# Optimization experiments

Hardware: AMD Instinct MI355X
Metric: run time of the kernel (lower is better)

## Reference

```python
import math
import jax, jax.numpy as jnp
from jax import lax

D_MODEL = 2048
BATCH = 2
SEQ = 4096
DEPTH = 2

GRID_W = 64
CTX_LEN = 256
D_FF = 5504
N_MOD = 9
CHUNK = 128
A_WIDTH = 1024
A_GROUPS = 8
A_GROUP_DIM = A_WIDTH // A_GROUPS
B_WIDTH = 1024
B_HEAD_DIM = 64
B_HEADS = B_WIDTH // B_HEAD_DIM
DECAY_LORA = 96
ICL_LORA = 96
GATE_LORA = 256
C_HEADS = 8
C_HEAD_DIM = 64
C_WIDTH = C_HEADS * 2 * C_HEAD_DIM
BRANCH_W = 1024
N_BRANCH = 3
PROJ_SIZES = (A_WIDTH, A_WIDTH, 3 * B_WIDTH, GATE_LORA, 2 * DECAY_LORA, 2 * ICL_LORA, 3 * C_WIDTH, N_BRANCH * D_MODEL)
PROJ_W = sum(PROJ_SIZES)
ROPE_BASE = 10000.0
ROPE_AXIS_DIM = C_HEAD_DIM // 2
Q_BLOCK = 128
NORM_EPS = 1e-6
LN_X_EPS = 64e-5


def rms_norm(x, g, eps=NORM_EPS):
    x32 = x.astype(jnp.float32)
    y = x32 * lax.rsqrt(jnp.mean(x32 * x32, axis=-1, keepdims=True) + eps)
    return (y * g.astype(jnp.float32)).astype(x.dtype)


def modulate(h, shift, scale):
    return h * (1 + scale) + shift


def swiglu(h, w_in, w_out):
    gate, up = jnp.split(h @ w_in, 2, axis=-1)
    return (jax.nn.silu(gate) * up) @ w_out


def split_proj(p):
    out, start = [], 0
    for n in PROJ_SIZES:
        out.append(p[..., start:start + n])
        start += n
    return out


def conv3_centered(x, w):
    xp = jnp.pad(x, ((0, 0), (1, 1), (0, 0)))
    return xp[:, :-2] * w[0] + xp[:, 1:-1] * w[1] + xp[:, 2:] * w[2]


def rope_tables(n_tokens, dtype):
    rows = n_tokens // GRID_W
    row = jnp.repeat(jnp.arange(rows), GRID_W).astype(jnp.float32)
    col = jnp.tile(jnp.arange(GRID_W), rows).astype(jnp.float32)
    inv = 1.0 / (ROPE_BASE ** (jnp.arange(0, ROPE_AXIS_DIM, 2, dtype=jnp.float32) / ROPE_AXIS_DIM))
    ar, ac = row[:, None] * inv, col[:, None] * inv
    return tuple(t[:, None, None, :].astype(dtype) for t in (jnp.cos(ar), jnp.sin(ar), jnp.cos(ac), jnp.sin(ac)))


def _rotate(x, cos, sin):
    x1, x2 = jnp.split(x, 2, axis=-1)
    return jnp.concatenate([x1 * cos - x2 * sin, x2 * cos + x1 * sin], axis=-1)


def rope_2d(x, tabs):
    cr, sr, cc, sc = tabs
    return jnp.concatenate([_rotate(x[..., :ROPE_AXIS_DIM], cr, sr), _rotate(x[..., ROPE_AXIS_DIM:], cc, sc)], axis=-1)


def gmlp_branch(pu, pv, v_norm, ws, bs):
    bn, t, _ = pu.shape
    u = jax.nn.gelu(pu)
    v = rms_norm(jax.nn.gelu(pv).reshape(bn, t, A_GROUPS, A_GROUP_DIM), v_norm.reshape(A_GROUPS, A_GROUP_DIM))
    v = v.reshape(bn, t // CHUNK, CHUNK, A_GROUPS, A_GROUP_DIM)
    sv = jnp.einsum('gpq,bnqgc->bnpgc', ws, v) + bs.T[:, :, None]
    return u * sv.reshape(bn, t, A_WIDTH)


def rwkv_prep(p_rkv, p_w, p_a, conv_w, w0, w_up, a0, a_up, k_k, k_a):
    r, k, v = jnp.split(conv3_centered(p_rkv, conv_w), 3, axis=-1)
    bn, t, _ = r.shape
    f32 = jnp.float32
    heads = lambda z: z.astype(f32).reshape(z.shape[:-1] + (B_HEADS, B_HEAD_DIM))
    w_lo = w0 + jnp.einsum('btdr,drc->btdc', jnp.tanh(p_w.reshape(bn, t, 2, DECAY_LORA)), w_up)
    decay = jnp.exp(-jnp.exp(-jax.nn.softplus(-w_lo.astype(f32)) - 0.5))
    a = jax.nn.sigmoid((a0 + jnp.einsum('btdr,drc->btdc', p_a.reshape(bn, t, 2, ICL_LORA), a_up)).astype(f32))
    kk = heads(k * k_k)
    kk = kk * lax.rsqrt(jnp.sum(kk * kk, axis=-1, keepdims=True) + 1e-12)
    k_dir = k.astype(f32)[:, :, None, :] * (1 + (a - 1) * k_a.astype(f32))
    return (heads(r), heads(k_dir), heads(v), kk, heads(decay), heads(a))


def wkv7_scan(s0, decay, k, v, kk, a, r, reverse):
    seqs = (decay, k, v, kk, kk * a) + ((r,) if r is not None else ())
    xs = tuple(jnp.moveaxis(z, 1, 0) for z in seqs)

    def step(s, inp):
        w_t, k_t, v_t, kk_t, b_t = inp[:5]
        sa = jnp.einsum('bhvk,bhk->bhv', s, kk_t)
        s = s * w_t[:, :, None, :] - sa[..., None] * b_t[:, :, None, :] + v_t[..., None] * k_t[:, :, None, :]
        if r is None:
            return s, None
        return s, jnp.einsum('bhvk,bhk->bhv', s, inp[5])

    s, ys = lax.scan(step, s0, xs, reverse=reverse)
    return s, (None if r is None else jnp.moveaxis(ys, 0, 1))


def rwkv_bidirectional(prep_l, prep_c, ctx_out):
    r_l, kd_l, v_l, kk_l, dec_l, a_l = prep_l
    r_c, kd_c, v_c, kk_c, dec_c, a_c = prep_c
    s0 = jnp.zeros((r_l.shape[0], B_HEADS, B_HEAD_DIM, B_HEAD_DIM), jnp.float32)
    o_l, o_c = None, None
    for d in (0, 1):
        rev = d == 1
        s_c, yc_d = wkv7_scan(s0, dec_c[:, :, d], kd_c[:, :, d], v_c, kk_c, a_c[:, :, d], r_c if ctx_out else None, rev)
        _, yl_d = wkv7_scan(s_c, dec_l[:, :, d], kd_l[:, :, d], v_l, kk_l, a_l[:, :, d], r_l, rev)
        o_l = yl_d if o_l is None else o_l + yl_d
        if ctx_out:
            o_c = yc_d if o_c is None else o_c + yc_d
    return o_l, o_c


def rwkv_out(y, prep, p_g, g_up, ln_g, ln_b, r_k, out_dtype):
    r, k_dir, v = prep[0], prep[1], prep[2]
    mu = jnp.mean(y, axis=-1, keepdims=True)
    var = jnp.mean(jnp.square(y - mu), axis=-1, keepdims=True)
    y = (y - mu) * lax.rsqrt(var + LN_X_EPS) * ln_g.reshape(B_HEADS, B_HEAD_DIM) + ln_b.reshape(B_HEADS, B_HEAD_DIM)
    k_bar = 0.5 * (k_dir[:, :, 0] + k_dir[:, :, 1])
    y = y + jnp.sum(r * k_bar * r_k, axis=-1, keepdims=True) * v
    g = jax.nn.sigmoid(p_g) @ g_up
    bn, t = y.shape[:2]
    return y.reshape(bn, t, B_WIDTH).astype(out_dtype) * g


def diff_heads(p):
    q, k, v = jnp.split(p, 3, axis=-1)
    bn, t, _ = p.shape
    return (q.reshape(bn, t, C_HEADS, 2, C_HEAD_DIM), k.reshape(bn, t, C_HEADS, 2, C_HEAD_DIM),
            v.reshape(bn, t, C_HEADS, 2 * C_HEAD_DIM))


def diff_attn(q, k, v, lam):
    s = jnp.einsum('bqhjd,bkhjd->bhjqk', q, k).astype(jnp.float32) * (C_HEAD_DIM ** -0.5)
    p = jax.nn.softmax(s, axis=-1)
    attn = p[:, :, 0] - lam * p[:, :, 1]
    return jnp.einsum('bhqk,bkhe->bqhe', attn.astype(v.dtype), v)


def diff_post(o, subln, lam_init):
    return (rms_norm(o, subln) * (1.0 - lam_init)).reshape(o.shape[0], o.shape[1], C_WIDTH)


def gated_merge(ys, p_gate, b_gate, w_branch, w_out):
    gates = jnp.split(p_gate, N_BRANCH, axis=-1)
    z = jax.nn.sigmoid(gates[0] + b_gate[0]) * (ys[0] @ w_branch[0])
    for i in range(1, N_BRANCH):
        z = z + jax.nn.sigmoid(gates[i] + b_gate[i]) * (ys[i] @ w_branch[i])
    return z @ w_out


def token_mixer(h, hc, lp, lam_init, tabs, ctx_out):
    pl = split_proj(h @ lp['w_in'])
    pc = split_proj(hc @ lp['w_in'])
    ya = gmlp_branch(pl[0], pl[1], lp['gm_v_norm'], lp['gm_ws'], lp['gm_bs'])
    rw_args = (lp['rw_conv'], lp['rw_w0'], lp['rw_w_up'], lp['rw_a0'], lp['rw_a_up'], lp['rw_k_k'], lp['rw_k_a'])
    prep_l = rwkv_prep(pl[2], pl[4], pl[5], *rw_args)
    prep_c = rwkv_prep(pc[2], pc[4], pc[5], *rw_args)
    o_l, o_c = rwkv_bidirectional(prep_l, prep_c, ctx_out)
    out_args = (lp['rw_g_up'], lp['rw_ln_g'], lp['rw_ln_b'], lp['rw_r_k'])
    yb = rwkv_out(o_l, prep_l, pl[3], *out_args, h.dtype)
    lam_v = lp['da_lam'].astype(jnp.float32)
    lam = jnp.exp(jnp.sum(lam_v[0] * lam_v[1])) - jnp.exp(jnp.sum(lam_v[2] * lam_v[3])) + lam_init
    ql, kl, vl = diff_heads(pl[6])
    ql = rope_2d(rms_norm(ql, lp['da_q_norm']), tabs)
    kl = rope_2d(rms_norm(kl, lp['da_k_norm']), tabs)
    qc_raw, kc_raw, vc = diff_heads(pc[6])
    kc = rms_norm(kc_raw, lp['da_k_norm'])
    k_all = jnp.concatenate([kl, kc], axis=1)
    v_all = jnp.concatenate([vl, vc], axis=1)
    bn, t = h.shape[0], h.shape[1]
    nb = t // Q_BLOCK
    qb = jnp.moveaxis(ql.reshape(bn, nb, Q_BLOCK, C_HEADS, 2, C_HEAD_DIM), 1, 0)
    ob = lax.map(lambda qq: diff_attn(qq, k_all, v_all, lam), qb)
    o = jnp.moveaxis(ob, 0, 1).reshape(bn, t, C_HEADS, 2 * C_HEAD_DIM)
    yc = diff_post(o, lp['da_subln'], lam_init)
    y = gated_merge([ya, yb, yc], pl[7], lp['b_gate'], lp['w_branch'], lp['w_out'])
    if not ctx_out:
        return y, None
    ya_c = gmlp_branch(pc[0], pc[1], lp['gm_v_norm'], lp['gm_ws'], lp['gm_bs'])
    yb_c = rwkv_out(o_c, prep_c, pc[3], *out_args, hc.dtype)
    qc = rms_norm(qc_raw, lp['da_q_norm'])
    yc_c = diff_post(diff_attn(qc, kc, vc, lam), lp['da_subln'], lam_init)
    y_ctx = gated_merge([ya_c, yb_c, yc_c], pc[7], lp['b_gate'], lp['w_branch'], lp['w_out'])
    return y, y_ctx


def layer_forward(x, xc, mod, modc, lp, lam_init, tabs, last):
    ada = lambda m, j: m[..., j:j + 1, :]

    def half_ffn(z, m, i, w):
        hn = modulate(rms_norm(z, lp['norm_g'][i]), ada(m, 3 * i), ada(m, 3 * i + 1))
        return z + 0.5 * ada(m, 3 * i + 2) * swiglu(hn, lp['ffn_w_in'][w], lp['ffn_w_out'][w])

    x = half_ffn(x, mod, 0, 0)
    xc = half_ffn(xc, modc, 0, 0)
    h = modulate(rms_norm(x, lp['norm_g'][1]), ada(mod, 3), ada(mod, 4))
    hc = modulate(rms_norm(xc, lp['norm_g'][1]), ada(modc, 3), ada(modc, 4))
    y, yc = token_mixer(h, hc, lp, lam_init, tabs, ctx_out=not last)
    x = x + ada(mod, 5) * y
    x = half_ffn(x, mod, 2, 1)
    if not last:
        xc = xc + ada(modc, 5) * yc
        xc = half_ffn(xc, modc, 2, 1)
    return x, xc


def setup_inputs(seed: int = 0) -> dict:
    key = jax.random.key(seed)
    ks = jax.random.split(key, 32)
    nrm = lambda k, shape, s: jax.random.normal(k, shape, jnp.float32) * s
    L = DEPTH
    return {
        'x': nrm(ks[0], (BATCH, SEQ, D_MODEL), 1.0),
        'c': nrm(ks[1], (BATCH, D_MODEL), 1.0),
        'ctx': nrm(ks[2], (BATCH, CTX_LEN, D_MODEL), 1.0),
        'c_ctx': nrm(ks[3], (D_MODEL,), 1.0),
        'w_ada': nrm(ks[4], (L, D_MODEL, N_MOD * D_MODEL), 0.5 * D_MODEL ** -0.5),
        'b_ada': nrm(ks[5], (L, N_MOD * D_MODEL), 0.02),
        'norm_g': 1.0 + nrm(ks[6], (L, 3, D_MODEL), 0.02),
        'ffn_w_in': nrm(ks[7], (L, 2, D_MODEL, 2 * D_FF), D_MODEL ** -0.5),
        'ffn_w_out': nrm(ks[8], (L, 2, D_FF, D_MODEL), D_FF ** -0.5),
        'w_in': nrm(ks[9], (L, D_MODEL, PROJ_W), D_MODEL ** -0.5),
        'gm_v_norm': 1.0 + nrm(ks[10], (L, A_WIDTH), 0.02),
        'gm_ws': nrm(ks[11], (L, A_GROUPS, CHUNK, CHUNK), CHUNK ** -0.5),
        'gm_bs': 1.0 + nrm(ks[12], (L, A_GROUPS, CHUNK), 0.02),
        'rw_conv': nrm(ks[13], (L, 3, 3 * B_WIDTH), 0.3).at[:, 1].add(1.0),
        'rw_w0': nrm(ks[14], (L, 2, B_WIDTH), 0.5),
        'rw_w_up': nrm(ks[15], (L, 2, DECAY_LORA, B_WIDTH), DECAY_LORA ** -0.5),
        'rw_a0': nrm(ks[16], (L, 2, B_WIDTH), 0.5),
        'rw_a_up': nrm(ks[17], (L, 2, ICL_LORA, B_WIDTH), ICL_LORA ** -0.5),
        'rw_g_up': nrm(ks[18], (L, GATE_LORA, B_WIDTH), GATE_LORA ** -0.5),
        'rw_k_k': 1.0 + nrm(ks[19], (L, B_WIDTH), 0.1),
        'rw_k_a': 1.0 + nrm(ks[20], (L, B_WIDTH), 0.1),
        'rw_r_k': nrm(ks[21], (L, B_HEADS, B_HEAD_DIM), 0.1),
        'rw_ln_g': 1.0 + nrm(ks[22], (L, B_WIDTH), 0.02),
        'rw_ln_b': nrm(ks[23], (L, B_WIDTH), 0.02),
        'da_q_norm': 1.0 + nrm(ks[24], (L, C_HEAD_DIM), 0.02),
        'da_k_norm': 1.0 + nrm(ks[25], (L, C_HEAD_DIM), 0.02),
        'da_lam': nrm(ks[26], (L, 4, C_HEAD_DIM), 0.1),
        'da_subln': 1.0 + nrm(ks[27], (L, 2 * C_HEAD_DIM), 0.02),
        'w_branch': nrm(ks[28], (L, N_BRANCH, BRANCH_W, D_MODEL), BRANCH_W ** -0.5),
        'b_gate': nrm(ks[29], (L, N_BRANCH, D_MODEL), 0.02),
        'w_out': nrm(ks[30], (L, D_MODEL, D_MODEL), D_MODEL ** -0.5),
    }


def reference(x, c, ctx, c_ctx, w_ada, b_ada, norm_g, ffn_w_in, ffn_w_out, w_in, gm_v_norm, gm_ws, gm_bs,
              rw_conv, rw_w0, rw_w_up, rw_a0, rw_a_up, rw_g_up, rw_k_k, rw_k_a, rw_r_k, rw_ln_g, rw_ln_b,
              da_q_norm, da_k_norm, da_lam, da_subln, w_branch, b_gate, w_out):
    tabs = rope_tables(x.shape[1], x.dtype)
    xc = ctx
    for l in range(DEPTH):
        lp = dict(norm_g=norm_g[l], ffn_w_in=ffn_w_in[l], ffn_w_out=ffn_w_out[l], w_in=w_in[l],
                  gm_v_norm=gm_v_norm[l], gm_ws=gm_ws[l], gm_bs=gm_bs[l], rw_conv=rw_conv[l],
                  rw_w0=rw_w0[l], rw_w_up=rw_w_up[l], rw_a0=rw_a0[l], rw_a_up=rw_a_up[l], rw_g_up=rw_g_up[l],
                  rw_k_k=rw_k_k[l], rw_k_a=rw_k_a[l], rw_r_k=rw_r_k[l], rw_ln_g=rw_ln_g[l], rw_ln_b=rw_ln_b[l],
                  da_q_norm=da_q_norm[l], da_k_norm=da_k_norm[l], da_lam=da_lam[l], da_subln=da_subln[l],
                  w_branch=w_branch[l], b_gate=b_gate[l], w_out=w_out[l])
        mod = (jax.nn.silu(c) @ w_ada[l] + b_ada[l]).reshape(c.shape[0], N_MOD, D_MODEL)
        modc = (jax.nn.silu(c_ctx) @ w_ada[l] + b_ada[l]).reshape(N_MOD, D_MODEL)
        lam_init = 0.8 - 0.6 * math.exp(-0.3 * l)
        x, xc = layer_forward(x, xc, mod, modc, lp, lam_init, tabs, last=(l == DEPTH - 1))
    return x
```

## Files before the change

kernel.hip:

```cpp
#include <hip/hip_runtime.h>
#include <cstdio>
#include <cstdint>
namespace pg8 {
#define PG8_LAS __attribute__((address_space(3)))
typedef unsigned short bf16_t;
typedef short bf16x8 __attribute__((ext_vector_type(8)));
typedef float f32x4 __attribute__((ext_vector_type(4)));
typedef unsigned u32x4 __attribute__((ext_vector_type(4)));
constexpr int BM = 256, BK = 64, HALF = 128, HTB = HALF * BK * 2  , STAGE_BYTES = 8 * HTB, NXCD = 8, WGM = 8;

__host__ __device__ __forceinline__ int lds_byte(int r, int c) { const int st = (r >> 4) * 2 + (c >> 5), rr = r & 15, cc = c & 31, ob = rr * 64 + cc * 2; return st * 1024 + (ob ^ (((ob >> 9) & 1) << 5)); }
__host__ __device__ __forceinline__ void stage_rc(int b, int& R, int& C) { const int st = b / 1024, sb = b % 1024, swz = sb ^ (((sb >> 9) & 1) << 5); R = (st >> 1) * 16 + swz / 64; C = (st & 1) * 32 + (swz % 64) / 2; }
__host__ __device__ __forceinline__ int perm32(int rho) { const int n = rho >> 4, i = rho & 15; return 8 * (i >> 2) + 4 * n + (i & 3); }

struct Unit { int pm, pn, ks, kn, aux; };
struct Gemm { const bf16_t* A; const bf16_t* Bt; int M, N, K; };

struct StaticOrder {
    int nM, nN, nwg, G, c;
    __host__ __device__ void init(int M, int N, int G_, int c_) { nM = M / BM; nN = N / BM; nwg = nM * nN; G = G_; c = c_; }
    __host__ __device__ bool next(int i, Unit& u) const {
        const long L = (long)i * G + c; if (L >= nwg) return false;
        int wgid = (int)L; { const int q = nwg / NXCD, r = nwg % NXCD, xcd = wgid % NXCD, off = wgid / NXCD; wgid = (xcd < r ? xcd * (q + 1) : r * (q + 1) + (xcd - r) * q) + off; }
        const int nig = WGM * nN, gid = wgid / nig, fm = gid * WGM, gsz = (nM - fm) < WGM ? (nM - fm) : WGM;
        u.pm = fm + ((wgid % nig) % gsz); u.pn = (wgid % nig) / gsz; u.ks = 0; u.kn = 0; u.aux = 0; return true;
    }
    __device__ __forceinline__ void a_ready(const Unit&) const {}
    __device__ __forceinline__ void done(const Unit&) const {}
};

__device__ __forceinline__ unsigned cvt_pk_bf16(float lo, float hi) { unsigned r; asm volatile("v_cvt_pk_bf16_f32 %0, %1, %2" : "=v"(r) : "v"(lo), "v"(hi)); return r; }
typedef float f32x2 __attribute__((ext_vector_type(2)));
typedef unsigned u32x2 __attribute__((ext_vector_type(2)));
__device__ __forceinline__ float fsigmoid(float x) { return __builtin_amdgcn_rcpf(1.f + __expf(-x)); }
__device__ __forceinline__ float bflo(unsigned w) { return __builtin_bit_cast(float, w << 16); }
__device__ __forceinline__ float bfhi(unsigned w) { return __builtin_bit_cast(float, w & 0xffff0000u); }

struct EpiSwiglu {
    static constexpr bool PERM = true, AFTER_DRAIN = false;
    bf16_t* H; int ldh;
    __device__ __forceinline__ void operator()(const f32x4 (&acc)[2][2][4][2], const Unit& u, int wr, int wc, int fr, int fq) const {
        const int col0 = u.pn * HALF + wc * 32 + 8 * fq, row0 = u.pm * BM + wr * 64 + fr;
#pragma unroll
        for (int ai = 0; ai < 2; ++ai)
#pragma unroll
            for (int m = 0; m < 4; ++m) {
                const f32x4 g0 = acc[ai][0][m][0], g1 = acc[ai][0][m][1], u0 = acc[ai][1][m][0], u1 = acc[ai][1][m][1];
                float o[8];
#pragma unroll
                for (int e = 0; e < 4; ++e) { o[e] = g0[e] * fsigmoid(g0[e]) * u0[e]; o[4 + e] = g1[e] * fsigmoid(g1[e]) * u1[e]; }
                u32x4 w; w.x = cvt_pk_bf16(o[0], o[1]); w.y = cvt_pk_bf16(o[2], o[3]); w.z = cvt_pk_bf16(o[4], o[5]); w.w = cvt_pk_bf16(o[6], o[7]);
                *(u32x4*)(H + (size_t)(row0 + ai * HALF + m * 16) * ldh + col0) = w;
            }
    }
};

struct EpiResid {
    static constexpr bool PERM = true, AFTER_DRAIN = false;
    const float* xin; long din; float* out; long dout; const float* gvec; int gstride; float scale; int nlat_tiles, tiles_per_set; bf16_t* part; int nctx_rows;
    __device__ __forceinline__ void operator()(const f32x4 (&acc)[2][2][4][2], const Unit& u, int wr, int wc, int fr, int fq) const {
        const bool isctx = u.pm >= nlat_tiles;
        const int set = isctx ? 2 : (u.pm / tiles_per_set);
        const float* gv = gvec + (size_t)set * gstride;
        const int colb = u.pn * BM + wc * 32 + 8 * fq;
        const long rbase = (long)(u.pm * BM + wr * 64 + fr) * 2048 + colb;
        const float* xi = xin + rbase + (isctx ? din : 0L); float* xo = out + rbase + (isctx ? dout : 0L);
        f32x4 gg[2][2];
#pragma unroll
        for (int bj = 0; bj < 2; ++bj)
#pragma unroll
            for (int n = 0; n < 2; ++n) gg[bj][n] = *(const f32x4*)(gv + colb + bj * HALF + 4 * n) * scale;
        if (u.kn != 0) {
            bf16_t* pp = part + ((size_t)u.aux * (size_t)nctx_rows + (size_t)((u.pm - nlat_tiles) * BM + wr * 64 + fr)) * 2048 + colb;
#pragma unroll
            for (int ai = 0; ai < 2; ++ai)
#pragma unroll
                for (int m = 0; m < 4; ++m)
#pragma unroll
                    for (int bj = 0; bj < 2; ++bj) { const f32x4 v0 = gg[bj][0] * acc[ai][bj][m][0], v1 = gg[bj][1] * acc[ai][bj][m][1];
                        u32x4 w; w.x = cvt_pk_bf16(v0[0], v0[1]); w.y = cvt_pk_bf16(v0[2], v0[3]); w.z = cvt_pk_bf16(v1[0], v1[1]); w.w = cvt_pk_bf16(v1[2], v1[3]);
                        *(u32x4*)(pp + (size_t)(ai * HALF + m * 16) * 2048 + bj * HALF) = w; }
            return;
        }
#pragma unroll
        for (int ai = 0; ai < 2; ++ai) {
            f32x4 xv[4][2][2];
#pragma unroll
            for (int m = 0; m < 4; ++m)
#pragma unroll
                for (int bj = 0; bj < 2; ++bj)
#pragma unroll
                    for (int n = 0; n < 2; ++n) xv[m][bj][n] = *(const f32x4*)(xi + (size_t)(ai * HALF + m * 16) * 2048 + bj * HALF + 4 * n);
#pragma unroll
            for (int m = 0; m < 4; ++m)
#pragma unroll
                for (int bj = 0; bj < 2; ++bj)
#pragma unroll
                    for (int n = 0; n < 2; ++n) *(f32x4*)(xo + (size_t)(ai * HALF + m * 16) * 2048 + bj * HALF + 4 * n) = xv[m][bj][n] + gg[bj][n] * acc[ai][bj][m][n];
        }
    }
};
struct SplitCtxOrder {
    int G, c, nlat_tiles, nctx_tiles, nsplit, ntk;
    __device__ __forceinline__ bool next(int i, Unit& u) const {
        const int e = i * G + c, nl = nlat_tiles * 8;
        if (e < nl) { u.pm = e >> 3; u.pn = e & 7; u.ks = 0; u.kn = 0; u.aux = 0; return true; }
        const int f = e - nl; if (f >= nctx_tiles * 8 * nsplit) return false;
        const int sp = f % nsplit, t = f / nsplit, np = ntk >> 1, p0 = sp * np / nsplit, p1 = (sp + 1) * np / nsplit;
        u.pm = nlat_tiles + (t >> 3); u.pn = t & 7; u.ks = 2 * p0; u.kn = 2 * (p1 - p0); u.aux = sp; return true;
    }
    __device__ __forceinline__ void a_ready(const Unit&) const {}
    __device__ __forceinline__ void done(const Unit&) const {}
};
struct LoraOrder : StaticOrder {
    __device__ __forceinline__ bool next(int i, Unit& u) const {
        if (!StaticOrder::next(i, u)) return false;
        const int sec = u.pn >> 2; int k4 = 4; asm volatile("" : "+s"(k4));
        u.ks = sec == 0 ? 0 : (sec <= 2 ? 4 : 8); u.kn = k4; return true;
    }
};

__device__ __forceinline__ float ftanh_e(float x) { return 1.f - 2.f * __builtin_amdgcn_rcpf(__expf(2.f * x) + 1.f); }
__device__ __forceinline__ float gelu_e(float x) { return 0.5f * x * (1.f + ftanh_e(0.7978845608f * (x + 0.044715f * x * x * x))); }
struct EpiProj {
    static constexpr bool PERM = true, AFTER_DRAIN = false;
    bf16_t* P; int ldp; bf16_t* ACT; bf16_t* QK; const float* qn; const float* kn; const float* rope; int nlat_rows, tseq;
    __device__ __forceinline__ void operator()(const f32x4 (&acc)[2][2][4][2], const Unit& u, int wr, int wc, int fr, int fq) const {
        const int pn = u.pn, row0 = u.pm * BM + wr * 64 + fr;
        if (pn >= 23 && pn <= 30) {
            const bool isq = pn <= 26; const int gi = (pn - 23) * 4 + wc;
            const float* gain = isq ? qn : kn;
            f32x4 gg[2][2];
#pragma unroll
            for (int bj = 0; bj < 2; ++bj)
#pragma unroll
                for (int n = 0; n < 2; ++n) gg[bj][n] = *(const f32x4*)(gain + bj * 32 + n * 16 + 4 * fq);
            const float qs = isq ? 0.18033688011112042f : 1.f;
#pragma unroll
            for (int ai = 0; ai < 2; ++ai)
#pragma unroll
                for (int m = 0; m < 4; ++m) {
                    const int row = row0 + ai * HALF + m * 16;
                    f32x4 x[2][2]; float ss = 0.f;
#pragma unroll
                    for (int bj = 0; bj < 2; ++bj)
#pragma unroll
                        for (int n = 0; n < 2; ++n) { x[bj][n] = acc[ai][bj][m][n]; ss += (x[bj][n][0] * x[bj][n][0] + x[bj][n][1] * x[bj][n][1]) + (x[bj][n][2] * x[bj][n][2] + x[bj][n][3] * x[bj][n][3]); }
                    ss += __shfl_xor(ss, 16); ss += __shfl_xor(ss, 32);
                    const float rinv = __builtin_amdgcn_rsqf(ss * (1.f / 64.f) + 1e-6f);
#pragma unroll
                    for (int bj = 0; bj < 2; ++bj)
#pragma unroll
                        for (int n = 0; n < 2; ++n) x[bj][n] = x[bj][n] * rinv * gg[bj][n];
                    if (row < nlat_rows) { const int t = row & (tseq - 1);
#pragma unroll
                        for (int bj = 0; bj < 2; ++bj) { const int p = bj == 0 ? (t >> 6) : (t & 63);
                            const f32x4 cs0 = *(const f32x4*)(rope + (p * 16 + 4 * fq) * 2), cs1 = *(const f32x4*)(rope + (p * 16 + 4 * fq) * 2 + 4);
                            const f32x4 c = {cs0[0], cs0[2], cs1[0], cs1[2]}, s = {cs0[1], cs0[3], cs1[1], cs1[3]};
                            const f32x4 a = x[bj][0], b2 = x[bj][1];
                            x[bj][0] = a * c - b2 * s; x[bj][1] = b2 * c + a * s; } }
                    bf16_t* dst = QK + (size_t)row * 2048 + gi * 64 + 8 * fq;
#pragma unroll
                    for (int bj = 0; bj < 2; ++bj) { const f32x4 v0 = x[bj][0] * qs, v1 = x[bj][1] * qs;
                        u32x4 w; w.x = cvt_pk_bf16(v0[0], v0[1]); w.y = cvt_pk_bf16(v0[2], v0[3]); w.z = cvt_pk_bf16(v1[0], v1[1]); w.w = cvt_pk_bf16(v1[2], v1[3]);
                        *(u32x4*)(dst + bj * 32) = w; }
                }
            return;
        }
        if (pn >= 20 && pn <= 22) {
#pragma unroll
            for (int bj = 0; bj < 2; ++bj) {
                const int cc = bj * HALF + wc * 32 + 8 * fq;
                int dcol, fn;
                if (pn == 20) { dcol = cc; fn = 1; }
                else if (pn == 21) { if (cc < 96) { dcol = 256 + cc; fn = 2; } else if (cc < 192) { dcol = 384 + (cc - 96); fn = 2; } else { dcol = 512 + (cc - 192); fn = 0; } }
                else { if (cc < 32) { dcol = 576 + cc; fn = 0; } else if (cc < 128) { dcol = 640 + (cc - 32); fn = 0; } else { dcol = -1; fn = 0; } }
                if (dcol < 0) continue;
#pragma unroll
                for (int ai = 0; ai < 2; ++ai)
#pragma unroll
                    for (int m = 0; m < 4; ++m) {
                        f32x4 v0 = acc[ai][bj][m][0], v1 = acc[ai][bj][m][1];
                        if (fn != 0) {
#pragma unroll
                            for (int e = 0; e < 4; ++e) { v0[e] = fn == 1 ? fsigmoid(v0[e]) : ftanh_e(v0[e]); v1[e] = fn == 1 ? fsigmoid(v1[e]) : ftanh_e(v1[e]); } }
                        u32x4 w; w.x = cvt_pk_bf16(v0[0], v0[1]); w.y = cvt_pk_bf16(v0[2], v0[3]); w.z = cvt_pk_bf16(v1[0], v1[1]); w.w = cvt_pk_bf16(v1[2], v1[3]);
                        *(u32x4*)(ACT + (size_t)(row0 + ai * HALF + m * 16) * 768 + dcol) = w;
                    }
            }
            return;
        }
        const bool dogelu = pn < 8;
        const int col0 = pn * BM + wc * 32 + 8 * fq;
#pragma unroll
        for (int ai = 0; ai < 2; ++ai)
#pragma unroll
            for (int m = 0; m < 4; ++m) {
                bf16_t* rowp = P + (size_t)(row0 + ai * HALF + m * 16) * ldp + col0;
#pragma unroll
                for (int bj = 0; bj < 2; ++bj) {
                    f32x4 v0 = acc[ai][bj][m][0], v1 = acc[ai][bj][m][1];
                    if (dogelu) {
#pragma unroll
                        for (int e = 0; e < 4; ++e) { v0[e] = gelu_e(v0[e]); v1[e] = gelu_e(v1[e]); } }
                    u32x4 w; w.x = cvt_pk_bf16(v0[0], v0[1]); w.y = cvt_pk_bf16(v0[2], v0[3]); w.z = cvt_pk_bf16(v1[0], v1[1]); w.w = cvt_pk_bf16(v1[2], v1[3]);
                    *(u32x4*)(rowp + bj * HALF) = w;
                }
            }
    }
};

struct EpiLora {
    static constexpr bool PERM = true, AFTER_DRAIN = false;
    bf16_t* LO; const float* w0; const float* a0;
    __device__ __forceinline__ void operator()(const f32x4 (&acc)[2][2][4][2], const Unit& u, int wr, int wc, int fr, int fq) const {
        const int sec = u.pn >> 2;
        const int col0 = u.pn * BM + wc * 32 + 8 * fq, row0 = u.pm * BM + wr * 64 + fr, c0 = col0 - sec * 1024;
        const float* bp = (sec <= 2 ? w0 + (sec <= 1 ? 0 : 1024) : a0 + (sec - 3) * 1024) + c0;
#pragma unroll
        for (int ai = 0; ai < 2; ++ai)
#pragma unroll
            for (int m = 0; m < 4; ++m) {
                bf16_t* rowp = LO + (size_t)(row0 + ai * HALF + m * 16) * 5120 + col0;
#pragma unroll
                for (int bj = 0; bj < 2; ++bj) {
                    f32x4 v[2];
#pragma unroll
                    for (int n = 0; n < 2; ++n) { v[n] = acc[ai][bj][m][n];
                        if (sec >= 1) { v[n] = v[n] + *(const f32x4*)(bp + bj * HALF + 4 * n);
#pragma unroll
                            for (int e = 0; e < 4; ++e) { const float s = fsigmoid(v[n][e]); v[n][e] = (sec <= 2) ? 0.8750356f * s : s; } } }
                    u32x4 w; w.x = cvt_pk_bf16(v[0][0], v[0][1]); w.y = cvt_pk_bf16(v[0][2], v[0][3]); w.z = cvt_pk_bf16(v[1][0], v[1][1]); w.w = cvt_pk_bf16(v[1][2], v[1][3]);
                    *(u32x4*)(rowp + bj * HALF) = w;
                }
                asm volatile("" ::: "memory");
            }
    }
};

struct EpiMerge {
    static constexpr bool PERM = true, AFTER_DRAIN = false;
    const bf16_t* pgate; int ldp;
    const float* bgate;
    float* ZF; bf16_t* Z; int mtiles;
    __device__ __forceinline__ void operator()(const f32x4 (&acc)[2][2][4][2], const Unit& u, int wr, int wc, int fr, int fq) const {
        const int br = u.pn >> 3, pn = u.pn & 7, pm = u.pm - mtiles * br;
        const int col0 = pn * BM + wc * 32 + 8 * fq, row0 = pm * BM + wr * 64 + fr;
        f32x4 bb[2][2];
#pragma unroll
        for (int bj = 0; bj < 2; ++bj)
#pragma unroll
            for (int n = 0; n < 2; ++n) bb[bj][n] = *(const f32x4*)(bgate + br * 2048 + col0 + bj * HALF + 4 * n);
#pragma unroll
        for (int ai = 0; ai < 2; ++ai)
#pragma unroll
            for (int mp = 0; mp < 2; ++mp) {
                u32x4 pg[2][2]; f32x4 zf[2][2][2];
#pragma unroll
                for (int mm = 0; mm < 2; ++mm)
#pragma unroll
                    for (int bj = 0; bj < 2; ++bj) { const size_t row = (size_t)(row0 + ai * HALF + (2 * mp + mm) * 16);
                        pg[mm][bj] = *(const u32x4*)(pgate + row * ldp + br * 2048 + col0 + bj * HALF);
                        if (br >= 1) { zf[mm][bj][0] = *(const f32x4*)(ZF + row * 2048 + col0 + bj * HALF); zf[mm][bj][1] = *(const f32x4*)(ZF + row * 2048 + col0 + bj * HALF + 4); } }
#pragma unroll
                for (int mm = 0; mm < 2; ++mm)
#pragma unroll
                    for (int bj = 0; bj < 2; ++bj) { const int m = 2 * mp + mm; const size_t row = (size_t)(row0 + ai * HALF + m * 16); const u32x4 q = pg[mm][bj];
                        f32x4 g0, g1;
                        g0[0] = bflo(q.x); g0[1] = bfhi(q.x); g0[2] = bflo(q.y); g0[3] = bfhi(q.y); g1[0] = bflo(q.z); g1[1] = bfhi(q.z); g1[2] = bflo(q.w); g1[3] = bfhi(q.w);
                        g0 = g0 + bb[bj][0]; g1 = g1 + bb[bj][1];
                        f32x4 v0, v1;
#pragma unroll
                        for (int e = 0; e < 4; ++e) { v0[e] = fsigmoid(g0[e]) * acc[ai][bj][m][0][e]; v1[e] = fsigmoid(g1[e]) * acc[ai][bj][m][1][e]; }
                        float* zp = ZF + row * 2048 + col0 + bj * HALF;
                        if (br >= 1) { v0 = v0 + zf[mm][bj][0]; v1 = v1 + zf[mm][bj][1]; }
                        if (br <= 1) { *(f32x4*)zp = v0; *(f32x4*)(zp + 4) = v1; }
                        else { u32x4 w; w.x = cvt_pk_bf16(v0[0], v0[1]); w.y = cvt_pk_bf16(v0[2], v0[3]); w.z = cvt_pk_bf16(v1[0], v1[1]); w.w = cvt_pk_bf16(v1[2], v1[3]);
                            *(u32x4*)(Z + row * 2048 + col0 + bj * HALF) = w; } }
            }
    }
};
struct MergeOrder {
    int G, c, mtiles, mactive;
    __device__ __forceinline__ bool next(int i, Unit& u) const {
        const int t = (i / 3) * G + c, br = i % 3; if (t >= mactive * 8) return false;
        u.pm = (t >> 3) + mtiles * br; u.pn = (t & 7) + 8 * br; u.ks = 0; u.kn = 0; u.aux = 0; return true;
    }
    __device__ __forceinline__ void a_ready(const Unit&) const {}
    __device__ __forceinline__ void done(const Unit&) const {}
};

template <class Epi, class Sched, bool ALIGN_EPI = false, bool SP2 = false>
__device__ __forceinline__ void gemm_phase(PG8_LAS unsigned char* lds, const Gemm g, const Sched& S, const Epi& E) {
    const int tid = threadIdx.x, wid = __builtin_amdgcn_readfirstlane(tid >> 6), lane = tid & 63, wr = wid >> 2, wc = wid & 3, fr = lane & 15, fq = lane >> 4;
    const int K = g.K, nt = K / BK;
    unsigned voffA[2], voffB[2];
#pragma unroll
    for (int i = 0; i < 2; ++i) { int R, C; stage_rc(tid * 16 + i * 8192, R, C); const int Rb = Epi::PERM ? ((R & ~31) + perm32(R & 31)) : R;
        voffA[i] = (unsigned)(R * K + C) * 2u; voffB[i] = (unsigned)(Rb * K + C) * 2u; }
    const size_t kstep = (size_t)(BK * 2);
    const size_t hstep = (size_t)HALF * K * 2;
    const size_t tstep = 2 * hstep;
    const unsigned ldsw = (unsigned)wid * 1024u;
    const int aoff = lds_byte(wr * 64 + fr, fq * 8), boff = lds_byte(wc * 32 + fr, fq * 8);
#define PG8_SA(b, h) (((b) * 2 + (h)) * HTB)
#define PG8_SB(b, h) ((4 + (b) * 2 + (h)) * HTB)
#define PG8_STAGE(bufoff, gbase, voff) do { _Pragma("unroll") for (int _i = 0; _i < 2; ++_i) \
        __builtin_amdgcn_global_load_lds((const unsigned*)((const char*)(gbase) + (voff)[_i]), (PG8_LAS unsigned*)(lds + (bufoff) + ldsw + _i * 8192), 16, 0, 0); } while (0)
#define PG8_LDA(dst, b, h) do { _Pragma("unroll") for (int m = 0; m < 4; ++m) _Pragma("unroll") for (int k = 0; k < 2; ++k) dst[m][k] = *(const PG8_LAS bf16x8*)(lds + PG8_SA(b, h) + aoff + m * 2048 + k * 1024); } while (0)
#define PG8_LDB(dst, b, h) do { _Pragma("unroll") for (int n = 0; n < 2; ++n) _Pragma("unroll") for (int k = 0; k < 2; ++k) dst[n][k] = *(const PG8_LAS bf16x8*)(lds + PG8_SB(b, h) + boff + n * 2048 + k * 1024); } while (0)
#define PG8_MMA(ai, bj, At, Bt) do { __builtin_amdgcn_s_setprio(1); _Pragma("unroll") for (int m = 0; m < 4; ++m) _Pragma("unroll") for (int n = 0; n < 2; ++n) _Pragma("unroll") for (int k = 0; k < 2; ++k) \
        acc[ai][bj][m][n] = __builtin_amdgcn_mfma_f32_16x16x32_bf16(Bt[n][k], At[m][k], acc[ai][bj][m][n], 0, 0, 0); __builtin_amdgcn_s_setprio(0); } while (0)
#define PG8_WAIT_V(n) asm volatile("s_waitcnt vmcnt(" #n ")" ::: "memory")
#define PG8_WAIT_L(n) asm volatile("s_waitcnt lgkmcnt(" #n ")" ::: "memory")
#define PG8_BAR __builtin_amdgcn_s_barrier()
#define PG8_SCHED __builtin_amdgcn_sched_barrier(0)
    Unit cur, nxt; int ui = 0;
    if (!S.next(0, cur)) return;
    f32x4 acc[2][2][4][2];
#pragma unroll
    for (int a = 0; a < 2; ++a)
#pragma unroll
        for (int b = 0; b < 2; ++b)
#pragma unroll
            for (int m = 0; m < 4; ++m)
#pragma unroll
                for (int n = 0; n < 2; ++n) acc[a][b][m][n] = (f32x4){0.f, 0.f, 0.f, 0.f};
    bf16x8 At[4][2], B0[2][2], B1[2][2];
    const char* cA = (const char*)g.A + (size_t)cur.pm * tstep + (size_t)cur.ks * kstep; const char* cB = (const char*)g.Bt + (size_t)cur.pn * tstep + (size_t)cur.ks * kstep;
    int ntc = cur.kn ? cur.kn : nt;
    S.a_ready(cur);
    if constexpr (SP2) {
        PG8_STAGE(PG8_SB(0, 0), cB, voffB); PG8_STAGE(PG8_SB(0, 1), cB + hstep, voffB); PG8_STAGE(PG8_SA(0, 0), cA, voffA); PG8_STAGE(PG8_SA(0, 1), cA + hstep, voffA);
        if (wr == 1) PG8_BAR;
        PG8_WAIT_V(2); PG8_BAR;
        PG8_STAGE(PG8_SB(1, 0), cB + kstep, voffB); PG8_STAGE(PG8_SA(1, 0), cA + kstep, voffA); PG8_STAGE(PG8_SB(1, 1), cB + hstep + kstep, voffB);
        PG8_WAIT_V(6); PG8_BAR;
    } else {
        PG8_STAGE(PG8_SB(0, 0), cB, voffB); PG8_STAGE(PG8_SA(0, 0), cA, voffA); PG8_STAGE(PG8_SB(0, 1), cB + hstep, voffB); PG8_STAGE(PG8_SA(0, 1), cA + hstep, voffA);
        if (wr == 1) PG8_BAR;
        PG8_WAIT_V(4); PG8_BAR;
        PG8_STAGE(PG8_SB(1, 0), cB + kstep, voffB); PG8_STAGE(PG8_SA(1, 0), cA + kstep, voffA); PG8_STAGE(PG8_SB(1, 1), cB + hstep + kstep, voffB);
        PG8_WAIT_V(6); PG8_BAR;
    }
    for (;;) {
        const bool has_next = S.next(ui + 1, nxt);
        const char* nA = has_next ? (const char*)g.A + (size_t)nxt.pm * tstep + (size_t)nxt.ks * kstep : cA; const char* nB = has_next ? (const char*)g.Bt + (size_t)nxt.pn * tstep + (size_t)nxt.ks * kstep : cB;
        for (int t = 0; t < ntc; t += 2) {
            const bool last = (t == ntc - 2);
            const char* a1 = cA + (size_t)(t + 1) * kstep;
            const char* a2 = last ? nA : cA + (size_t)(t + 2) * kstep; const char* b2 = last ? nB : cB + (size_t)(t + 2) * kstep;
            const char* a3 = a2 + kstep; const char* b3 = b2 + kstep;
            if (last && has_next) S.a_ready(nxt);
            if constexpr (SP2) {
            PG8_LDB(B0, 0, 0); PG8_LDB(B1, 0, 1); PG8_SCHED; PG8_LDA(At, 0, 0); PG8_STAGE(PG8_SA(1, 1), a1 + hstep, voffA);
            PG8_WAIT_V(8); PG8_WAIT_L(0); PG8_BAR; PG8_MMA(0, 0, At, B0); PG8_MMA(0, 1, At, B1); PG8_BAR; PG8_SCHED;
            PG8_LDA(At, 0, 1); PG8_STAGE(PG8_SB(0, 0), b2, voffB); PG8_STAGE(PG8_SB(0, 1), b2 + hstep, voffB); PG8_STAGE(PG8_SA(0, 0), a2, voffA);
            PG8_WAIT_V(8); PG8_WAIT_L(0); PG8_BAR; PG8_MMA(1, 0, At, B0); PG8_MMA(1, 1, At, B1); PG8_BAR; PG8_SCHED;
            PG8_LDB(B0, 1, 0); PG8_LDB(B1, 1, 1); PG8_SCHED; PG8_LDA(At, 1, 0); PG8_STAGE(PG8_SA(0, 1), a2 + hstep, voffA);
            PG8_WAIT_V(8); PG8_WAIT_L(0); PG8_BAR; PG8_MMA(0, 0, At, B0); PG8_MMA(0, 1, At, B1); PG8_BAR; PG8_SCHED;
            PG8_LDA(At, 1, 1); PG8_STAGE(PG8_SB(1, 0), b3, voffB); PG8_STAGE(PG8_SB(1, 1), b3 + hstep, voffB); PG8_STAGE(PG8_SA(1, 0), a3, voffA);
            PG8_WAIT_V(8); PG8_WAIT_L(0); PG8_BAR; PG8_MMA(1, 0, At, B0); PG8_MMA(1, 1, At, B1); PG8_BAR; PG8_SCHED;
            } else {
            PG8_LDB(B0, 0, 0); PG8_SCHED; PG8_LDA(At, 0, 0); PG8_STAGE(PG8_SA(1, 1), a1 + hstep, voffA);
            PG8_WAIT_L(8); PG8_BAR; PG8_WAIT_L(0); PG8_MMA(0, 0, At, B0); PG8_BAR; PG8_SCHED;
            PG8_LDB(B1, 0, 1); PG8_STAGE(PG8_SB(0, 0), b2, voffB);
            PG8_BAR; PG8_WAIT_L(0); PG8_MMA(0, 1, At, B1); PG8_BAR;
            PG8_LDA(At, 0, 1); PG8_STAGE(PG8_SA(0, 0), a2, voffA);
            PG8_BAR; PG8_WAIT_L(0); PG8_MMA(1, 0, At, B0); PG8_BAR; PG8_SCHED;
            PG8_STAGE(PG8_SB(0, 1), b2 + hstep, voffB);
            PG8_WAIT_V(6); PG8_BAR; PG8_MMA(1, 1, At, B1); PG8_BAR;
            PG8_LDB(B0, 1, 0); PG8_SCHED; PG8_LDA(At, 1, 0); PG8_STAGE(PG8_SA(0, 1), a2 + hstep, voffA);
            PG8_WAIT_L(8); PG8_BAR; PG8_WAIT_L(0); PG8_MMA(0, 0, At, B0); PG8_BAR; PG8_SCHED;
            PG8_LDB(B1, 1, 1); PG8_STAGE(PG8_SB(1, 0), b3, voffB);
            PG8_BAR; PG8_WAIT_L(0); PG8_MMA(0, 1, At, B1); PG8_BAR;
            PG8_LDA(At, 1, 1); PG8_STAGE(PG8_SA(1, 0), a3, voffA);
            PG8_BAR; PG8_WAIT_L(0); PG8_MMA(1, 0, At, B0); PG8_BAR; PG8_SCHED;
            PG8_STAGE(PG8_SB(1, 1), b3 + hstep, voffB);
            PG8_WAIT_V(6); PG8_BAR; PG8_MMA(1, 1, At, B1); PG8_BAR;
            }
        }
        if constexpr (ALIGN_EPI) { if (wr == 0) PG8_BAR; }
        if constexpr (!Epi::AFTER_DRAIN) { E(acc, cur, wr, wc, fr, fq); S.done(cur); }
        if (!has_next) break;
#pragma unroll
        for (int a = 0; a < 2; ++a)
#pragma unroll
            for (int b = 0; b < 2; ++b)
#pragma unroll
                for (int m = 0; m < 4; ++m)
#pragma unroll
                    for (int n = 0; n < 2; ++n) acc[a][b][m][n] = (f32x4){0.f, 0.f, 0.f, 0.f};
        cur = nxt; cA = nA; cB = nB; ++ui; ntc = cur.kn ? cur.kn : nt;
        if constexpr (ALIGN_EPI) { if (wr == 1) PG8_BAR; }
    }
    PG8_WAIT_V(0);
    if constexpr (!ALIGN_EPI) { if (wr == 0) PG8_BAR; }
    PG8_BAR;
    if constexpr (Epi::AFTER_DRAIN) { E.fused(acc, cur, wr, wc, fr, fq, lds, wid, lane); S.done(cur); }
#undef PG8_SA
#undef PG8_SB
#undef PG8_STAGE
#undef PG8_LDA
#undef PG8_LDB
#undef PG8_MMA
#undef PG8_WAIT_V
#undef PG8_WAIT_L
#undef PG8_BAR
#undef PG8_SCHED
}
}

constexpr int NWAVES = 8, NTHR = NWAVES * 64;
constexpr int DM = 2048, FF = 5504, FF2 = 2 * FF, NLAT = 8192, NCTX = 512, MT = NLAT + NCTX, TSEQ = 4096, TCTX = 256;
constexpr int PROJ = 14976, PROJP = 15104;
constexpr int P_U = 0, P_V = 1024, P_RKV = 2048, P_G = 5120, P_W = 5376, P_A = 5568, P_QKV = 5760, P_GATE = 8832;
constexpr int P_V2 = 31 * 256, P_GATE2 = 35 * 256;
constexpr int ACTW = 768, LOW = 5120;
constexpr int NLAYER = 2, NMOD = 9;

constexpr size_t MiB = 1u << 20;
constexpr size_t al(size_t x) { return (x + MiB - 1) / MiB * MiB; }
constexpr size_t WS_CTL = 0, CTL_ZERO_BYTES = 1 * MiB;
constexpr size_t WS_MODS = 1 * MiB;
constexpr size_t WS_ROPE = WS_MODS + al((size_t)NLAYER * 3 * NMOD * DM * 4);
constexpr size_t WS_WF1 = WS_ROPE + MiB;
constexpr size_t SZ_WF1 = (size_t)FF2 * DM * 2;
constexpr size_t WS_WF2 = WS_WF1 + al(4 * SZ_WF1);
constexpr size_t SZ_WF2 = (size_t)DM * FF * 2;
constexpr size_t WS_WIN = WS_WF2 + al(4 * SZ_WF2);
constexpr size_t SZ_WIN = (size_t)PROJP * DM * 2;
constexpr size_t WS_WLO = WS_WIN + al(2 * SZ_WIN);
constexpr size_t SZ_WLO = (size_t)LOW * ACTW * 2;
constexpr size_t WS_WBR = WS_WLO + al(2 * SZ_WLO);
constexpr size_t SZ_WBR = (size_t)3 * DM * 1024 * 2;
constexpr size_t WS_WOUT = WS_WBR + al(2 * SZ_WBR);
constexpr size_t SZ_WOUT = (size_t)DM * DM * 2;
constexpr size_t WS_XS = WS_WOUT + al(2 * SZ_WOUT);
constexpr size_t WS_XN = WS_XS + al((size_t)MT * DM * 4);
constexpr size_t WS_P = WS_XN + al((size_t)MT * DM * 2);
constexpr size_t WS_R1 = WS_P + al((size_t)MT * PROJP * 2);
constexpr size_t WS_ACT = WS_R1 + al((size_t)MT * LOW * 4);
constexpr size_t WS_RKVK = WS_ACT + al((size_t)MT * ACTW * 2);
constexpr size_t WS_QK = WS_RKVK + al((size_t)MT * 4096 * 2);
constexpr size_t WS_YS = WS_QK + al((size_t)MT * DM * 2);
constexpr size_t WS_Y3 = WS_YS + al((size_t)2 * MT * 1024 * 4);
constexpr size_t WS_OJ = WS_Y3 + al((size_t)3 * MT * 1024 * 2);
constexpr size_t WS_PART = WS_OJ + al((size_t)2 * MT * 1024 * 4);
constexpr size_t WS_END = WS_PART + al((size_t)16 * NCTX * DM * 4);

constexpr int CW_TMO = 0, CW_CODE = 1, CW_BAR = 4096;

constexpr int RING_BYTES = 131072, LDSCTL_OFF = RING_BYTES, MISC_OFF = LDSCTL_OFF + 320, LDS_BYTES = 147456;

#define GAS __attribute__((address_space(1)))
#define LAS __attribute__((address_space(3)))
typedef unsigned short bf16;
typedef unsigned v4u __attribute__((ext_vector_type(4)));
typedef unsigned v2u __attribute__((ext_vector_type(2)));
typedef float f32x4 __attribute__((ext_vector_type(4)));
typedef short bf16x8 __attribute__((ext_vector_type(8)));
typedef GAS unsigned gu32;
#define RLX_AGENT __ATOMIC_RELAXED, __HIP_MEMORY_SCOPE_AGENT
__device__ __forceinline__ unsigned f2bf(float f) { unsigned u = __builtin_bit_cast(unsigned, f); return (u + 0x7fffu + ((u >> 16) & 1u)) >> 16; }
__device__ __forceinline__ unsigned pk2(float lo, float hi) { return f2bf(lo) | (f2bf(hi) << 16); }
__device__ __forceinline__ float bflo(unsigned w) { return __builtin_bit_cast(float, w << 16); }
__device__ __forceinline__ float bfhi(unsigned w) { return __builtin_bit_cast(float, w & 0xffff0000u); }
__device__ __forceinline__ float bf1(bf16 h) { return __builtin_bit_cast(float, (unsigned)h << 16); }
__device__ __forceinline__ void unpack8(const v4u w, float (&f)[8]) { f[0] = bflo(w.x); f[1] = bfhi(w.x); f[2] = bflo(w.y); f[3] = bfhi(w.y); f[4] = bflo(w.z); f[5] = bfhi(w.z); f[6] = bflo(w.w); f[7] = bfhi(w.w); }
__device__ __forceinline__ v4u pack8(const float (&f)[8]) { v4u w; w.x = pk2(f[0], f[1]); w.y = pk2(f[2], f[3]); w.z = pk2(f[4], f[5]); w.w = pk2(f[6], f[7]); return w; }
__device__ __forceinline__ float fsigm(float x) { return __builtin_amdgcn_rcpf(1.f + __expf(-x)); }
__device__ __forceinline__ float ftanh(float x) { return 1.f - 2.f * __builtin_amdgcn_rcpf(__expf(2.f * x) + 1.f); }
__device__ __forceinline__ float gelu_t(float x) { return 0.5f * x * (1.f + ftanh(0.7978845608f * (x + 0.044715f * x * x * x))); }
__device__ __forceinline__ float wave_sum(float v) {
#pragma unroll
    for (int o = 1; o < 64; o <<= 1) v += __shfl_xor(v, o);
    return v;
}
#define XB_TMO      128
#define XB_XCNT(j)  (256  + 64 * (j))
#define XB_XSUB(j)  (1280 + 64 * (j))
#define XB_XGEN(j)  (2304 + 64 * (j))
#define XB_TOP      3328
#define XB_TOPGEN   3392
#define XCD_BAR_WORDS 3456
#define XB_SPIN_CAP (1u << 18)

__device__ __forceinline__ unsigned xb_ld(unsigned* p)              { return __hip_atomic_load(p, __ATOMIC_RELAXED, __HIP_MEMORY_SCOPE_AGENT); }
__device__ __forceinline__ unsigned xb_add(unsigned* p, unsigned v) { return __hip_atomic_fetch_add(p, v, __ATOMIC_RELAXED, __HIP_MEMORY_SCOPE_AGENT); }
__device__ __forceinline__ unsigned xb_xcc_id() { return (unsigned)__builtin_amdgcn_s_getreg((3 << 11) | 20) & 0xFu; }
#define XB_SPIN(cond, bar) do { unsigned _sp = 0; while (cond) { __builtin_amdgcn_s_sleep(1); \
    if ((++_sp & 255u) == 0u) { if (xb_ld(&(bar)[XB_TMO])) break; if (_sp > XB_SPIN_CAP) { atomicAdd(&(bar)[XB_TMO], 1u); break; } } } } while (0)

struct XcdBarrier {
    unsigned* bar; unsigned x;
    volatile LAS unsigned* st;
};

__device__ __forceinline__ XcdBarrier xcd_barrier_post(unsigned* bar, volatile LAS unsigned* st) {
    XcdBarrier b; b.bar = bar; b.x = xb_xcc_id(); b.st = st;
    if (threadIdx.x == 0) (void)xb_add(&bar[XB_XCNT(b.x)], 1u);
    return b;
}
__device__ __forceinline__ void xcd_barrier_complete(unsigned* bar, unsigned x, unsigned& nloc, unsigned& nx) {
    const unsigned G = gridDim.x * gridDim.y * gridDim.z;
    unsigned sum, cnt, mine, sp = 0u;
    for (;;) {
        sum = 0u; cnt = 0u; mine = 0u;
#pragma unroll
        for (unsigned j = 0; j < 16; ++j) { const unsigned c = xb_ld(&bar[XB_XCNT(j)]); sum += c; cnt += (c > 0u) ? 1u : 0u; mine = (j == x) ? c : mine; }
        if (sum == G) break;
        __builtin_amdgcn_s_sleep(1);
        if ((++sp & 255u) == 0u) { if (xb_ld(&bar[XB_TMO])) break; if (sp > XB_SPIN_CAP) { atomicAdd(&bar[XB_TMO], 1u); break; } }
    }
    nloc = mine > 0u ? mine : 1u; nx = cnt > 0u ? cnt : 1u;
}

__device__ __forceinline__ void xcd_barrier(const XcdBarrier& b) {
    asm volatile("s_waitcnt vmcnt(0)" ::: "memory");
    __syncthreads();
    if (threadIdx.x == 0) {
        unsigned* bar = b.bar;
        __builtin_amdgcn_s_waitcnt(0);
        unsigned nloc = b.st[0], nx = b.st[1];
        if (nloc == 0u) { xcd_barrier_complete(bar, b.x, nloc, nx); b.st[0] = nloc; b.st[1] = nx; }
        const unsigned old = xb_add(&bar[XB_XSUB(b.x)], 1u);
        const unsigned gen = old / nloc;
        if (old + 1u == (gen + 1u) * nloc) {
            __builtin_amdgcn_fence(__ATOMIC_RELEASE, "agent");
            asm volatile("s_waitcnt vmcnt(0)" ::: "memory");
            const unsigned og = xb_add(&bar[XB_TOP], 1u);
            const unsigned tg = og / nx;
            if (og + 1u == (tg + 1u) * nx) xb_add(&bar[XB_TOPGEN], 1u);
            else XB_SPIN(xb_ld(&bar[XB_TOPGEN]) == tg, bar);
            __builtin_amdgcn_fence(__ATOMIC_ACQUIRE, "agent");
            xb_add(&bar[XB_XGEN(b.x)], 1u);
            asm volatile("s_waitcnt vmcnt(0)" ::: "memory");
        } else {
            XB_SPIN(xb_ld(&bar[XB_XGEN(b.x)]) == gen, bar);
            __builtin_amdgcn_fence(__ATOMIC_ACQUIRE, "agent");
            asm volatile("s_waitcnt vmcnt(0)" ::: "memory");
        }
    }
    __syncthreads();
}

struct Args { const float* in[31]; float* out; unsigned char* ws; int ph_lo, ph_hi; };
enum In { I_X = 0, I_C, I_CTX, I_CCTX, I_WADA, I_BADA, I_NORMG, I_FFNIN, I_FFNOUT, I_WIN, I_GMVN, I_GMWS, I_GMBS, I_CONV, I_W0, I_WUP, I_A0, I_AUP, I_GUP, I_KK, I_KA, I_RK, I_LNG, I_LNB,
          I_QN, I_KN, I_LAM, I_SUBLN, I_WBR, I_BGATE, I_WOUT };

__device__ __forceinline__ void ph_ada(const Args& a, int l, LAS unsigned char* lds, int tid, int vcu, int G) {
    LAS float* sc = (LAS float*)lds;
    LAS float* red = sc + 3 * 2048;
    const float* c = a.in[I_C]; const float* cc = a.in[I_CCTX];
    for (int i = tid; i < 3 * 2048; i += NTHR) { const float x = i < 4096 ? c[i] : cc[i - 4096]; sc[i] = x * fsigm(x); }
    __syncthreads();
    const int lane = tid & 63, wave = tid >> 6;
    float* mods = (float*)(a.ws + WS_MODS);
    for (int u = vcu; u < 288; u += G) {
        const int jc = u, j = jc * 64 + lane;
        const float* W = a.in[I_WADA] + (size_t)l * 2048 * 18432 + j;
        float s0 = 0.f, s1 = 0.f, s2 = 0.f;
        const int k0 = wave * 256;
#pragma unroll 16
        for (int k = 0; k < 256; ++k) { const float w = W[(size_t)(k0 + k) * 18432]; s0 += sc[k0 + k] * w; s1 += sc[2048 + k0 + k] * w; s2 += sc[4096 + k0 + k] * w; }
        red[(wave * 3 + 0) * 64 + lane] = s0; red[(wave * 3 + 1) * 64 + lane] = s1; red[(wave * 3 + 2) * 64 + lane] = s2;
        __syncthreads();
        if (wave < 3) { float s = a.in[I_BADA][(size_t)l * 18432 + j];
#pragma unroll
            for (int w8 = 0; w8 < 8; ++w8) s += red[(w8 * 3 + wave) * 64 + lane];
            mods[(size_t)(l * 3 + wave) * 18432 + j] = s; }
        __syncthreads();
    }
}
__device__ __forceinline__ void transpose_item(const float* W, int N, int sc0, bf16* WT, int Kd, int nd0, int k0, LAS float* scr, int lane, bool permq = false) {
    if (sc0 >= 0) {
#pragma unroll
        for (int i = 0; i < 32; ++i) { const int kk = 2 * i + (lane >> 5); scr[kk * 33 + (lane & 31)] = W[(size_t)(k0 + kk) * N + sc0 + (lane & 31)]; }
    } else {
#pragma unroll 8
        for (int i = 0; i < 32; ++i) { const int kk = 2 * i + (lane >> 5); scr[kk * 33 + (lane & 31)] = 0.f; }
    }
    asm volatile("s_waitcnt lgkmcnt(0)" ::: "memory");
    const int c = lane & 7;
#pragma unroll
    for (int j = 0; j < 4; ++j) { const int n = (lane >> 3) + 8 * j;
        const int ns = permq ? (((n & 7) < 4) ? 4 * (n >> 3) + (n & 7) : 16 + 4 * (n >> 3) + (n & 7) - 4) : n;
        const LAS float* s = scr + (8 * c) * 33 + ns;
        v4u o; o.x = pk2(s[0 * 33], s[1 * 33]); o.y = pk2(s[2 * 33], s[3 * 33]); o.z = pk2(s[4 * 33], s[5 * 33]); o.w = pk2(s[6 * 33], s[7 * 33]);
        *(GAS v4u*)(WT + (size_t)(nd0 + n) * Kd + k0 + 8 * c) = o; }
    asm volatile("s_waitcnt lgkmcnt(0)" ::: "memory");
}
__device__ __forceinline__ void ph_weights(const Args& a, int l, LAS unsigned char* lds, int tid, int vcu, int G) {
    const int lane = tid & 63, wave = tid >> 6;
    LAS float* scr = (LAS float*)(lds + wave * 16384);
    const int gw = vcu * NWAVES + wave, NGW = G * NWAVES;
    constexpr int I_F1 = 32 * (FF2 / 32), I_F2 = (FF / 64) * (DM / 32), I_IN = 32 * (PROJP / 32), I_BR = 16 * (DM / 32), I_WO = 32 * (DM / 32);
    constexpr int NITEMS = 2 * I_F1 + 2 * I_F2 + I_IN + 3 * I_BR + I_WO;
    unsigned char* ws = a.ws;
    for (int it = gw; it < NITEMS; it += NGW) {
        int r = it;
        if (r < 2 * I_F1) { const int mi = l * 2 + r / I_F1, q = r % I_F1, nb = q % (FF2 / 32), kb = q / (FF2 / 32), nd0 = 32 * nb, pn = nd0 >> 8, rr = nd0 & 255;
            const int sc0 = rr < 128 ? pn * 128 + rr : FF + pn * 128 + (rr - 128);
            transpose_item(a.in[I_FFNIN] + (size_t)mi * DM * FF2, FF2, sc0, (bf16*)(ws + WS_WF1 + (size_t)mi * SZ_WF1), DM, nd0, 64 * kb, scr, lane); continue; }
        r -= 2 * I_F1;
        if (r < 2 * I_F2) { const int mi = l * 2 + r / I_F2, q = r % I_F2, nb = q % (DM / 32), kb = q / (DM / 32);
            transpose_item(a.in[I_FFNOUT] + (size_t)mi * FF * DM, DM, 32 * nb, (bf16*)(ws + WS_WF2 + (size_t)mi * SZ_WF2), FF, 32 * nb, 64 * kb, scr, lane); continue; }
        r -= 2 * I_F2;
        if (r < I_IN) { const int mi = l, q = r, nb = q % (PROJP / 32), kb = q / (PROJP / 32), nd0 = 32 * nb, T = nd0 >> 8, cc = nd0 & 255;
            int sc0; bool pq = false;
            if (T <= 21) sc0 = nd0;
            else if (T == 22) sc0 = cc < 128 ? nd0 : -1;
            else if (T <= 30) { sc0 = P_QKV + ((T - 23) * 4 + ((cc >> 5) & 3)) * 64 + (cc >> 7) * 32; pq = true; }
            else if (T <= 34) sc0 = P_QKV + 2048 + (nd0 - 31 * 256);
            else sc0 = P_GATE + (nd0 - 35 * 256);
            transpose_item(a.in[I_WIN] + (size_t)mi * DM * PROJ, PROJ, sc0, (bf16*)(ws + WS_WIN + (size_t)mi * SZ_WIN), DM, nd0, 64 * kb, scr, lane, pq); continue; }
        r -= I_IN;
        if (r < 3 * I_BR) { const int mi = l * 3 + r / I_BR, q = r % I_BR, nb = q % (DM / 32), kb = q / (DM / 32);
            transpose_item(a.in[I_WBR] + (size_t)mi * 1024 * DM, DM, 32 * nb, (bf16*)(ws + WS_WBR + (size_t)mi * ((size_t)DM * 1024 * 2)), 1024, 32 * nb, 64 * kb, scr, lane); continue; }
        r -= 3 * I_BR;
        { const int mi = l, q = r, nb = q % (DM / 32), kb = q / (DM / 32);
            transpose_item(a.in[I_WOUT] + (size_t)mi * DM * DM, DM, 32 * nb, (bf16*)(ws + WS_WOUT + (size_t)mi * SZ_WOUT), DM, 32 * nb, 64 * kb, scr, lane); }
    }
}
__device__ __forceinline__ void ph_small(const Args& a, int tid, int vcu, int G) {
    unsigned char* ws = a.ws;
    const int gt = vcu * NTHR + tid, NGT = G * NTHR;
    for (int i = gt; i < NLAYER * LOW * (ACTW / 8); i += NGT) {
        const int l = i / (LOW * (ACTW / 8)), q = i % (LOW * (ACTW / 8)), n = q / (ACTW / 8), k0 = (q % (ACTW / 8)) * 8, sec = n >> 10, cc = n & 1023;
        float f[8];
#pragma unroll
        for (int e = 0; e < 8; ++e) { const int k = k0 + e; float v = 0.f;
            if (sec == 0) { if (k < 256) v = a.in[I_GUP][((size_t)l * 256 + k) * 1024 + cc]; }
            else if (sec <= 2) { const int d = sec - 1, kb = 256 + 128 * d; if (k >= kb && k < kb + 96) v = a.in[I_WUP][((size_t)(l * 2 + d) * 96 + (k - kb)) * 1024 + cc]; }
            else { const int d = sec - 3, kb = 512 + 128 * d; if (k >= kb && k < kb + 96) v = a.in[I_AUP][((size_t)(l * 2 + d) * 96 + (k - kb)) * 1024 + cc]; }
            f[e] = v; }
        *(GAS v4u*)((bf16*)(ws + WS_WLO) + ((size_t)l * LOW + n) * ACTW + k0) = pack8(f);
    }
    for (int i = gt; i < 64 * 16; i += NGT) { const int p = i >> 4, ii = i & 15;
        const float inv = exp2f(-(float)(2 * ii) * (1.f / 32.f) * 13.287712379549449f);
        const float rev = (float)p * inv * 0.15915494309189535f;
        float* rt = (float*)(ws + WS_ROPE) + 2 * i; rt[0] = __builtin_amdgcn_cosf(rev); rt[1] = __builtin_amdgcn_sinf(rev); }
}

__device__ __forceinline__ void norm_row_store(f32x4 (&v)[8], int m, const float* gain, const float* mods, int si, bf16* XN, int lane) {
    float ss = 0.f;
#pragma unroll
    for (int j = 0; j < 8; ++j) ss += (v[j].x * v[j].x + v[j].y * v[j].y) + (v[j].z * v[j].z + v[j].w * v[j].w);
    const float rinv = 1.f / sqrtf(wave_sum(ss) * (1.f / DM) + 1e-6f);
    const int set = m < TSEQ ? 0 : (m < NLAT ? 1 : 2);
    const float* sh = mods + (size_t)(set * NMOD + si) * DM; const float* scl = sh + DM;
#pragma unroll
    for (int j = 0; j < 8; ++j) { const int col = 4 * lane + 256 * j;
        const f32x4 g = *(const GAS f32x4*)(gain + col), s1 = *(const GAS f32x4*)(scl + col), s0 = *(const GAS f32x4*)(sh + col);
        const f32x4 o = (v[j] * rinv * g) * (s1 + 1.f) + s0;
        v2u w; w.x = pk2(o.x, o.y); w.y = pk2(o.z, o.w);
        *(GAS v2u*)(XN + (size_t)m * DM + col) = w; }
}
__device__ __forceinline__ void ph_norm(const float* xl, const float* xc, const float* gain, const float* mods  , int si, bf16* XN, float* xs_out, const bf16* part, int nsplit, int nrows, int gw, int NGW, int lane) {
    for (int m = gw; m < NLAT; m += 2 * NGW) {
        const int m2 = m + NGW; const bool two = m2 < NLAT;
        f32x4 v[8], u[8];
#pragma unroll
        for (int j = 0; j < 8; ++j) v[j] = *(const GAS f32x4*)(xl + (size_t)m * DM + 4 * lane + 256 * j);
        if (two) {
#pragma unroll
            for (int j = 0; j < 8; ++j) u[j] = *(const GAS f32x4*)(xl + (size_t)m2 * DM + 4 * lane + 256 * j); }
        norm_row_store(v, m, gain, mods, si, XN, lane);
        if (two) norm_row_store(u, m2, gain, mods, si, XN, lane);
    }
    if (nrows > NLAT && (gw & 3) == 0) for (int r = gw >> 2; r < NCTX; r += NGW >> 2) {
        const int m = NLAT + r;
        f32x4 v[8];
#pragma unroll
        for (int j = 0; j < 8; ++j) v[j] = *(const GAS f32x4*)(xc + (size_t)r * DM + 4 * lane + 256 * j);
        if (part != nullptr)
#pragma nounroll
        for (int s = 0; s < nsplit; s += 4) {
            v2u p[4][8];
#pragma unroll
            for (int q = 0; q < 4; ++q)
#pragma unroll
                for (int j = 0; j < 8; ++j) p[q][j] = *(const GAS v2u*)(part + ((size_t)(s + q) * NCTX + r) * DM + 4 * lane + 256 * j);
#pragma unroll
            for (int q = 0; q < 4; ++q)
#pragma unroll
                for (int j = 0; j < 8; ++j) { v[j].x += bflo(p[q][j].x); v[j].y += bfhi(p[q][j].x); v[j].z += bflo(p[q][j].y); v[j].w += bfhi(p[q][j].y); } }
#pragma unroll
        for (int j = 0; j < 8; ++j) *(GAS f32x4*)(xs_out + (size_t)m * DM + 4 * lane + 256 * j) = v[j];
        norm_row_store(v, m, gain, mods, si, XN, lane);
    }
}

struct RkvkItem { v4u x[3][3]; int m, c0; bool hp, hn; };
__device__ __forceinline__ void rkvk_load(RkvkItem& it, const bf16* P, int i) {
    const int m = i >> 7, c0 = (i & 127) * 8; it.m = m; it.c0 = c0;
    const int t = m < NLAT ? (m & (TSEQ - 1)) : ((m - NLAT) & (TCTX - 1)), tl = m < NLAT ? TSEQ : TCTX;
    it.hp = t > 0; it.hn = t < tl - 1;
#pragma unroll
    for (int sec = 0; sec < 3; ++sec) { const bf16* pc = P + (size_t)m * PROJP + P_RKV + sec * 1024 + c0;
        it.x[sec][1] = *(const GAS v4u*)pc;
        it.x[sec][0] = it.hp ? *(const GAS v4u*)(pc - PROJP) : (v4u){0u, 0u, 0u, 0u};
        it.x[sec][2] = it.hn ? *(const GAS v4u*)(pc + PROJP) : (v4u){0u, 0u, 0u, 0u}; }
}
__device__ __forceinline__ void rkvk_finish(const RkvkItem& it, bf16* RK, const float* cw, const float* kkw) {
    const int c0 = it.c0; float rkv[3][8];
#pragma unroll
    for (int sec = 0; sec < 3; ++sec) { const int col = sec * 1024 + c0; float x0[8], x1[8], x2[8];
        unpack8(it.x[sec][0], x0); unpack8(it.x[sec][1], x1); unpack8(it.x[sec][2], x2);
#pragma unroll
        for (int e = 0; e < 8; ++e) rkv[sec][e] = x1[e] * cw[3072 + col + e] + x0[e] * cw[col + e] + x2[e] * cw[2 * 3072 + col + e]; }
    float kk8[8]; float ss = 0.f;
#pragma unroll
    for (int e = 0; e < 8; ++e) { kk8[e] = rkv[1][e] * kkw[c0 + e]; ss += kk8[e] * kk8[e]; }
    ss += __shfl_xor(ss, 1); ss += __shfl_xor(ss, 2); ss += __shfl_xor(ss, 4);
    const float rinv = 1.f / sqrtf(ss + 1e-12f);
    GAS v4u* dst = (GAS v4u*)(RK + (size_t)it.m * 4096 + c0 * 4);
#pragma unroll
    for (int j = 0; j < 4; ++j) { v4u o; o.x = pk2(rkv[0][2 * j], rkv[1][2 * j]); o.y = pk2(rkv[2][2 * j], kk8[2 * j] * rinv); o.z = pk2(rkv[0][2 * j + 1], rkv[1][2 * j + 1]); o.w = pk2(rkv[2][2 * j + 1], kk8[2 * j + 1] * rinv); dst[j] = o; }
}
__device__ __forceinline__ void ph_e1(const Args& a, int l, int gt, int NGT) {
    const bf16* P = (const bf16*)(a.ws + WS_P); bf16* RK = (bf16*)(a.ws + WS_RKVK);
    const float* cw = a.in[I_CONV] + (size_t)l * 3 * 3072; const float* kkw = a.in[I_KK] + l * 1024;
    constexpr int NI = MT * 128;
    for (int i = gt; i < NI; i += 2 * NGT) {
        RkvkItem A, B; const bool two = i + NGT < NI;
        rkvk_load(A, P, i); if (two) rkvk_load(B, P, i + NGT);
        rkvk_finish(A, RK, cw, kkw); if (two) rkvk_finish(B, RK, cw, kkw);
    }
}

__device__ __forceinline__ void ph_gmlp(const Args& a, int l, LAS unsigned char* lds, int tid, int vcu, int G) {
    constexpr int VP = 136;
    LAS bf16* vnT = (LAS bf16*)lds;
    const bf16* P = (const bf16*)(a.ws + WS_P); bf16* YA = (bf16*)(a.ws + WS_Y3);
    const float* vng = a.in[I_GMVN] + l * 1024; const float* wsm = a.in[I_GMWS] + (size_t)l * 8 * 128 * 128; const float* bs = a.in[I_GMBS] + l * 8 * 128;
    const int lane = tid & 63, w = tid >> 6, fr = lane & 15, fq = lane >> 4;
    for (int u = vcu; u < (MT / 128) * 8; u += G) {
        const int n = u >> 3, g = u & 7, m0 = n * 128;
        { const int q = tid >> 2, qt = tid & 3; const bf16* src = P + (size_t)(m0 + q) * PROJP + P_V + g * 128 + qt * 32;
            float v[32]; float ss = 0.f;
#pragma unroll
            for (int j = 0; j < 4; ++j) { float f[8]; unpack8(*(const GAS v4u*)(src + 8 * j), f);
#pragma unroll
                for (int e = 0; e < 8; ++e) { const float x = f[e]; v[8 * j + e] = x; ss += x * x; } }
            ss += __shfl_xor(ss, 1); ss += __shfl_xor(ss, 2);
            const float rinv = 1.f / sqrtf(ss * (1.f / 128.f) + 1e-6f);
#pragma unroll
            for (int e = 0; e < 32; ++e) { const int c = qt * 32 + e; vnT[c * VP + q] = (bf16)f2bf(v[e] * rinv * vng[g * 128 + c]); } }
        __syncthreads();
        pg8::f32x4 acc[8];
#pragma unroll
        for (int cb = 0; cb < 8; ++cb) acc[cb] = (pg8::f32x4){0.f, 0.f, 0.f, 0.f};
#pragma unroll
        for (int ks = 0; ks < 4; ++ks) {
            const float* wr = wsm + ((size_t)g * 128 + 16 * w + fr) * 128 + ks * 32 + 8 * fq;
            const f32x4 w0 = *(const GAS f32x4*)wr, w1 = *(const GAS f32x4*)(wr + 4);
            v4u aw; aw.x = pk2(w0.x, w0.y); aw.y = pk2(w0.z, w0.w); aw.z = pk2(w1.x, w1.y); aw.w = pk2(w1.z, w1.w);
            const bf16x8 af = __builtin_bit_cast(bf16x8, aw);
#pragma unroll
            for (int cb = 0; cb < 8; ++cb) { const bf16x8 bfr = *(const LAS bf16x8*)(vnT + (cb * 16 + fr) * VP + ks * 32 + 8 * fq);
                acc[cb] = __builtin_amdgcn_mfma_f32_16x16x32_bf16(af, bfr, acc[cb], 0, 0, 0); }
        }
#pragma unroll
        for (int cb = 0; cb < 8; ++cb)
#pragma unroll
            for (int i = 0; i < 4; ++i) { const int p = 16 * w + 4 * fq + i, c = cb * 16 + fr;
                const float pu = bf1(P[(size_t)(m0 + p) * PROJP + P_U + g * 128 + c]);
                YA[(size_t)(m0 + p) * 1024 + g * 128 + c] = (bf16)f2bf(pu * (acc[cb][i] + bs[g * 128 + p])); }
        __syncthreads();
    }
}

namespace att {
using bf16x8 = __attribute__((ext_vector_type(8))) short;
using s16x4  = __attribute__((ext_vector_type(4))) short;
using f32x16 = __attribute__((ext_vector_type(16))) float;
using u32x4  = __attribute__((ext_vector_type(4))) unsigned;
constexpr int NW = 8, QBLK = 32, KVBLK = 64;
constexpr float THRL = 11.5f;
constexpr int SHM_V = KVBLK * 128 * 2, SHM_K = KVBLK * 64 * 2, SHM_ATTN = 2 * SHM_V + 2 * SHM_K + NW * 64 * 4;
#define KSWZ(row, colB) ((row) * 128 + ((colB) ^ ((((row) >> 1) & 7) << 4)))
#define SBAR() __builtin_amdgcn_sched_barrier(0)
__device__ __forceinline__ int crow(int r, int hi) { return (r & 3) + 8 * (r >> 2) + 4 * hi; }
__device__ __forceinline__ unsigned cvtpk(float lo, float hi) { unsigned r; asm volatile("v_cvt_pk_bf16_f32 %0, %1, %2" : "=v"(r) : "v"(lo), "v"(hi)); return r; }
__device__ __forceinline__ void partialSM(f32x16& p0, f32x16& p1, float& m_reg, float& mn, float& alpha) {
  float pmax = p0[0];
#pragma unroll
  for (int r = 1; r < 16; ++r) pmax = fmaxf(pmax, p0[r]);
#pragma unroll
  for (int r = 0; r < 16; ++r) pmax = fmaxf(pmax, p1[r]);
  { auto rr = __builtin_amdgcn_permlane32_swap(__float_as_uint(pmax), __float_as_uint(pmax), false, false);
    pmax = fmaxf(__uint_as_float(rr[0]), __uint_as_float(rr[1])); }
  if (__builtin_expect(__all(pmax - m_reg <= THRL), 1)) { mn = m_reg; alpha = 1.f; }
  else { mn = fmaxf(m_reg, pmax); alpha = __builtin_amdgcn_exp2f(m_reg - mn); m_reg = mn; }
#pragma unroll
  for (int r = 0; r < 16; ++r) p0[r] = p0[r] - mn;
#pragma unroll
  for (int r = 0; r < 16; ++r) p1[r] = p1[r] - mn;
#pragma unroll
  for (int r = 0; r < 16; ++r) p0[r] = __builtin_amdgcn_exp2f(p0[r]);
}
__device__ __forceinline__ void finishSM(f32x16& p0, f32x16& p1, float alpha, float& l_reg, bf16x8& pa0, bf16x8& pa1, bf16x8& pa2, bf16x8& pa3) {
#pragma unroll
  for (int r = 0; r < 16; ++r) p1[r] = __builtin_amdgcn_exp2f(p1[r]);
  float ps = 0;
#pragma unroll
  for (int r = 0; r < 16; ++r) ps += p0[r];
#pragma unroll
  for (int r = 0; r < 16; ++r) ps += p1[r];
  { auto rr = __builtin_amdgcn_permlane32_swap(__float_as_uint(ps), __float_as_uint(ps), false, false);
    ps = __uint_as_float(rr[0]) + __uint_as_float(rr[1]); }
  l_reg = l_reg * alpha + ps;
#define PK4(P, BASE, OUT) do { unsigned a0 = cvtpk(P[BASE + 0], P[BASE + 1]), a1 = cvtpk(P[BASE + 2], P[BASE + 3]);   \
    unsigned b0 = cvtpk(P[BASE + 4], P[BASE + 5]), b1 = cvtpk(P[BASE + 6], P[BASE + 7]);                              \
    auto r0 = __builtin_amdgcn_permlane32_swap(a0, b0, false, false); auto r1 = __builtin_amdgcn_permlane32_swap(a1, b1, false, false); \
    u32x4 w = {r0[0], r1[0], r0[1], r1[1]}; OUT = *reinterpret_cast<bf16x8*>(&w); } while (0)
  PK4(p0, 0, pa0); PK4(p0, 8, pa1); PK4(p1, 0, pa2); PK4(p1, 8, pa3);
#undef PK4
}
__device__ __forceinline__ void qkt(f32x16& p0, f32x16& p1, const unsigned short* Ks, const bf16x8* qr, int r32, int hi) {
  p0 = f32x16{}; p1 = f32x16{};
#pragma unroll
  for (int d0 = 0; d0 < 4; ++d0) { int cb = (d0 * 16 + hi * 8) * 2;
    bf16x8 b0 = *reinterpret_cast<const bf16x8*>((const char*)Ks + KSWZ(r32, cb));
    bf16x8 b1 = *reinterpret_cast<const bf16x8*>((const char*)Ks + KSWZ(32 + r32, cb));
    p0 = __builtin_amdgcn_mfma_f32_32x32x16_bf16(b0, qr[d0], p0, 0, 0, 0);
    p1 = __builtin_amdgcn_mfma_f32_32x32x16_bf16(b1, qr[d0], p1, 0, 0, 0); }
}
__device__ __forceinline__ int v_st(int k, int c) { const int kk = (k & ~0xC) | ((k & 4) << 1) | ((k & 8) >> 1); return ((kk >> 3) * 4 + (c >> 5)) * 512 + ((kk & 7) * 32 + (c & 31)) * 2; }
__device__ __forceinline__ int v_rd_base(int lane) { return ((lane & 3) << 3) | (((lane >> 2) & 3) << 6) | (((lane >> 4) & 1) << 5) | (((lane >> 5) & 1) << 8); }
constexpr int v_rd_off(int d0, int ks, int half) { return d0 * 512 + ks * 4096 + half * 2048; }
template <int OFF> __device__ __forceinline__ s16x4 tr_read(int vb) {
  s16x4 r; asm volatile("ds_read_b64_tr_b16 %0, %1 offset:%2" : "=&v"(r) : "v"(vb), "i"(OFF) : "memory"); return r;
}
template <int D0> __device__ __forceinline__ void pv_one(f32x16& od, int vb, bf16x8 pa0, bf16x8 pa1, bf16x8 pa2, bf16x8 pa3) {
  const s16x4 l0 = tr_read<v_rd_off(D0, 0, 0)>(vb), h0 = tr_read<v_rd_off(D0, 0, 1)>(vb), l1 = tr_read<v_rd_off(D0, 1, 0)>(vb), h1 = tr_read<v_rd_off(D0, 1, 1)>(vb);
  const s16x4 l2 = tr_read<v_rd_off(D0, 2, 0)>(vb), h2 = tr_read<v_rd_off(D0, 2, 1)>(vb), l3 = tr_read<v_rd_off(D0, 3, 0)>(vb), h3 = tr_read<v_rd_off(D0, 3, 1)>(vb);
  asm volatile("s_waitcnt lgkmcnt(0)" ::: "memory"); SBAR();
#define PK(L, H) (bf16x8){L[0], L[1], L[2], L[3], H[0], H[1], H[2], H[3]}
  od = __builtin_amdgcn_mfma_f32_32x32x16_bf16(pa0, PK(l0, h0), od, 0, 0, 0);
  od = __builtin_amdgcn_mfma_f32_32x32x16_bf16(pa1, PK(l1, h1), od, 0, 0, 0);
  od = __builtin_amdgcn_mfma_f32_32x32x16_bf16(pa2, PK(l2, h2), od, 0, 0, 0);
  od = __builtin_amdgcn_mfma_f32_32x32x16_bf16(pa3, PK(l3, h3), od, 0, 0, 0);
#undef PK
}
__device__ __forceinline__ void pv_d0(f32x16* o, int vb, bf16x8 pa0, bf16x8 pa1, bf16x8 pa2, bf16x8 pa3) {
  pv_one<0>(o[0], vb, pa0, pa1, pa2, pa3); pv_one<1>(o[1], vb, pa0, pa1, pa2, pa3); pv_one<2>(o[2], vb, pa0, pa1, pa2, pa3); pv_one<3>(o[3], vb, pa0, pa1, pa2, pa3);
}
__device__ __forceinline__ void attn_unit(const unsigned short* __restrict__ Qb, const unsigned short* __restrict__ Kb, const unsigned short* __restrict__ Vb,
                                          unsigned short* __restrict__ Ob, int NT, int ntl, int klat, int kctx, char* lds) {
  constexpr int LDQ = 2048, LDKK = 2048, LDV = 15104, LDO = 1024;
  const int tid = threadIdx.x, wid = tid >> 6, lane = tid & 63, r32 = lane & 31, hi = lane >> 5;
  unsigned short* V_lds = (unsigned short*)lds; unsigned short* K_lds = (unsigned short*)(lds + 2 * SHM_V);
  float* ws = (float*)(lds + 2 * SHM_V + 2 * SHM_K) + wid * 64; float* li_l = ws; float* al_l = ws + 32;
  float m_reg = -1e30f, l_reg = 0; f32x16 o[4] = {}; bf16x8 qr[4];
  const unsigned short* Qw = Qb + (long)(wid * QBLK + r32) * LDQ + hi * 8;
#pragma unroll
  for (int d0 = 0; d0 < 4; ++d0) qr[d0] = *reinterpret_cast<const bf16x8*>(Qw + d0 * 16);
  const int sr = tid >> 4, sc = (tid & 15) * 8, vst0 = v_st(sr, sc), vst1 = v_st(32 + sr, sc);
  const int kr = tid >> 3, kc = (tid & 7) * 8, kst = KSWZ(kr, kc * 2);
  const int vb0 = (int)(uintptr_t)V_lds + v_rd_base(lane);
  struct { bf16x8 vs0, vs1, ks0; } sr_[2];
#define KROW(t) ((t) < ntl ? klat + 64 * (t) : kctx + 64 * ((t) - ntl))
#define SLOAD(i, t) do { const long k0_ = KROW(t); sr_[i].vs0 = *reinterpret_cast<const bf16x8*>(&Vb[(k0_ + sr) * LDV + sc]); sr_[i].vs1 = *reinterpret_cast<const bf16x8*>(&Vb[(k0_ + 32 + sr) * LDV + sc]); \
    sr_[i].ks0 = *reinterpret_cast<const bf16x8*>(&Kb[(k0_ + kr) * LDKK + kc]); } while (0)
#define SWRITE(b, i) do { *(bf16x8*)((char*)V_lds + (b) * SHM_V + vst0) = sr_[i].vs0; *(bf16x8*)((char*)V_lds + (b) * SHM_V + vst1) = sr_[i].vs1; \
    *(bf16x8*)((char*)K_lds + (b) * SHM_K + kst) = sr_[i].ks0; } while (0)
#define SWAIT() asm volatile("s_waitcnt vmcnt(3)" ::: "memory")
#define RESC(a) do { if (__any((a) < 1.f)) { if (hi == 0) al_l[r32] = (a); asm volatile("s_waitcnt lgkmcnt(0)" ::: "memory"); \
    _Pragma("unroll") for (int d = 0; d < 4; ++d) _Pragma("unroll") for (int r = 0; r < 16; ++r) o[d][r] *= al_l[crow(r, hi)]; } } while (0)
  f32x16 pA0, pA1, pB0, pB1; float mnA, mnB, alA, alB; bf16x8 pa0, pa1, pa2, pa3;
  constexpr int SE = 0, SO = 1;
  SLOAD(SE, 0); asm volatile("s_waitcnt vmcnt(0)" ::: "memory"); SWRITE(0, SE); __syncthreads();
  qkt(pA0, pA1, K_lds, qr, r32, hi); partialSM(pA0, pA1, m_reg, mnA, alA);
  SLOAD(SO, 1); if (2 < NT) SLOAD(SE, 2);
  SWAIT(); SWRITE(1, SO); __syncthreads();
  for (int j = 1; j + 1 < NT; j += 2) {
    SBAR(); qkt(pB0, pB1, (const unsigned short*)((char*)K_lds + SHM_K), qr, r32, hi);
    finishSM(pA0, pA1, alA, l_reg, pa0, pa1, pa2, pa3); SBAR();
    SLOAD(SO, j + 2); SBAR();
    pv_d0(o, vb0, pa0, pa1, pa2, pa3); partialSM(pB0, pB1, m_reg, mnB, alB);
    __syncthreads(); SWAIT(); SWRITE(0, SE);
    RESC(alB); __syncthreads();
    SBAR(); qkt(pA0, pA1, K_lds, qr, r32, hi);
    finishSM(pB0, pB1, alB, l_reg, pa0, pa1, pa2, pa3); SBAR();
    if (j + 3 < NT) SLOAD(SE, j + 3); SBAR();
    pv_d0(o, vb0 + (int)SHM_V, pa0, pa1, pa2, pa3); partialSM(pA0, pA1, m_reg, mnA, alA);
    __syncthreads(); SWAIT(); SWRITE(1, SO);
    RESC(alA); __syncthreads();
  }
  SBAR(); qkt(pB0, pB1, (const unsigned short*)((char*)K_lds + SHM_K), qr, r32, hi);
  finishSM(pA0, pA1, alA, l_reg, pa0, pa1, pa2, pa3); SBAR();
  pv_d0(o, vb0, pa0, pa1, pa2, pa3); partialSM(pB0, pB1, m_reg, mnB, alB);
  __syncthreads(); RESC(alB);
  finishSM(pB0, pB1, alB, l_reg, pa0, pa1, pa2, pa3); SBAR();
  pv_d0(o, vb0 + (int)SHM_V, pa0, pa1, pa2, pa3);
  if (hi == 0) li_l[r32] = l_reg; asm volatile("s_waitcnt lgkmcnt(0)" ::: "memory");
  float rli[16];
#pragma unroll
  for (int r = 0; r < 16; ++r) rli[r] = __builtin_amdgcn_rcpf(li_l[crow(r, hi)]);
  unsigned short* Ow = Ob + (long)(wid * QBLK) * LDO;
#pragma unroll
  for (int r = 0; r < 16; ++r) { int orow = crow(r, hi);
#pragma unroll
    for (int d0 = 0; d0 < 4; ++d0) Ow[(long)orow * LDO + d0 * 32 + r32] = (unsigned short)(cvtpk(o[d0][r] * rli[r], 0.f) & 0xffffu); }
  __syncthreads();
#undef KROW
#undef SLOAD
#undef SWRITE
#undef SWAIT
#undef RESC
}
#undef KSWZ
#undef SBAR
}

__device__ __forceinline__ void ph_attn(const Args& a, bool ctx_out, char* lds, int widx, int wstride) {
    const unsigned short* QK = (const unsigned short*)(a.ws + WS_QK); const unsigned short* P = (const unsigned short*)(a.ws + WS_P); unsigned short* OJ = (unsigned short*)(a.ws + WS_OJ);
    const int nunits = ctx_out ? 544 : 512;
    for (int u = widx; u < nunits; u += wstride) {
        int b, hj, qrow0, NT, ntl;
        if (u < 512) { b = u >> 8; hj = (u >> 4) & 15; qrow0 = b * TSEQ + (u & 15) * 256; NT = 68; ntl = 64; }
        else { const int uu = u - 512; b = uu >> 4; hj = uu & 15; qrow0 = NLAT + b * TCTX; NT = 4; ntl = 0; }
        att::attn_unit(QK + (size_t)qrow0 * DM + hj * 64, QK + 1024 + hj * 64, P + P_V2 + (hj >> 1) * 128,
                       OJ + ((size_t)(hj & 1) * MT + qrow0) * 1024 + (hj >> 1) * 128, NT, ntl, b * TSEQ, NLAT + b * TCTX, lds);
    }
}

constexpr int SC_STEP = 768, SC_BLK = 32, SC_BUF = SC_BLK * SC_STEP + 256, SC_Y = 2 * SC_BUF, SC_LDS = SC_Y + 2 * SC_BLK * 64 * 4 + 256;
__device__ __forceinline__ int scan_row(int i, int b, int d) { return i < TCTX ? NLAT + b * TCTX + (d ? TCTX - 1 - i : i) : b * TSEQ + (d ? TSEQ - 1 - (i - TCTX) : (i - TCTX)); }
typedef __amdgpu_buffer_rsrc_t rsrc_t;
typedef short s16x4 __attribute__((ext_vector_type(4)));
typedef __bf16 bf16x2_t __attribute__((ext_vector_type(2)));
typedef float f32x2_t __attribute__((ext_vector_type(2)));
__device__ __forceinline__ unsigned cvtpk_c(float lo, float hi) { f32x2_t v = {lo, hi}; bf16x2_t b = __builtin_convertvector(v, bf16x2_t); return __builtin_bit_cast(unsigned, b); }
__device__ __forceinline__ void scan_fill(rsrc_t LOr, rsrc_t RKr, float kav, LAS unsigned char* buf, int blk, int b, int h, int d, int hw, int lane) {
    const int i0 = blk * SC_BLK, m0 = scan_row(i0, b, d), dir = d ? -1 : 1;
    const int lo0 = (m0 * LOW + 1024 + d * 1024 + h * 64) * 2, lostep = dir * LOW * 2;
    const int rk0 = (m0 * 16 + h) * 512, rkstep = dir * 8192;
    const int inext = i0 + 8 * hw + 8, mn = inext < TCTX + TSEQ ? scan_row(inext, b, d) : m0;
    const int pp = (((lane >> 5) * 4 + ((lane >> 2) & 3)) * 8 + 4 * ((lane >> 4) & 1) + (lane & 3)) * 2;
    float wv[SC_BLK], av[8]; v2u rec[9];
#pragma unroll
    for (int st = 0; st < SC_BLK; ++st) wv[st] = bf1((bf16)__builtin_amdgcn_raw_buffer_load_b16(LOr, lane * 2, lo0 + st * lostep, 0));
#pragma unroll
    for (int q = 0; q < 8; ++q) { av[q] = bf1((bf16)__builtin_amdgcn_raw_buffer_load_b16(LOr, lane * 2, lo0 + 4096 + (8 * hw + q) * lostep, 0));
        rec[q] = __builtin_amdgcn_raw_buffer_load_b64(RKr, lane * 8, rk0 + (8 * hw + q) * rkstep, 0); }
    rec[8] = __builtin_amdgcn_raw_buffer_load_b64(RKr, lane * 8, (mn * 16 + h) * 512, 0);
    asm volatile("" ::: "memory");
#pragma unroll
    for (int st = 0; st < SC_BLK; ++st) wv[st] = __builtin_amdgcn_exp2f(-wv[st]);
    float g = 1.f;
#pragma unroll
    for (int st = 0; st < SC_BLK; ++st) { if (st < 8 * hw) g *= wv[st]; }
    float gl = 1.f;
#pragma unroll
    for (int st = 0; st < SC_BLK; ++st) gl *= wv[st];
#pragma unroll
    for (int q = 0; q < 8; ++q) {
        const float wq = hw == 0 ? wv[q] : (hw == 1 ? wv[8 + q] : (hw == 2 ? wv[16 + q] : wv[24 + q]));
        g *= wq;
        const float ig = __builtin_amdgcn_rcpf(g);
        const float rv = bflo(rec[q].x), kv = bfhi(rec[q].x), vv = bflo(rec[q].y), kkv = bfhi(rec[q].y), kkn = bfhi(rec[q + 1].y);
        LAS unsigned char* o = buf + (8 * hw + q) * SC_STEP;
        ((LAS unsigned*)o)[lane] = pg8::cvt_pk_bf16(kv * (1.f + (av[q] - 1.f) * kav) * ig, -(kkv * av[q] * ig));
        *(LAS bf16*)(o + 256 + pp) = (bf16)f2bf(kkn * g); *(LAS bf16*)(o + 384 + pp) = (bf16)f2bf(rv * g);
        ((LAS float*)(o + 512))[lane] = vv;
    }
    if (hw == 0) ((LAS float*)(buf + SC_BLK * SC_STEP))[lane] = gl;
}
__device__ __forceinline__ void scan_unit(const Args& a, int l, int u, LAS unsigned char* lds, int tid) {
    const rsrc_t LOr = __builtin_amdgcn_make_buffer_rsrc((void*)(a.ws + WS_R1), 0, MT * LOW * 2, 0x00020000);
    const rsrc_t RKr = __builtin_amdgcn_make_buffer_rsrc((void*)(a.ws + WS_RKVK), 0, MT * 4096 * 2, 0x00020000);
    const rsrc_t YSr = __builtin_amdgcn_make_buffer_rsrc((void*)(a.ws + WS_YS), 0, 2 * MT * 1024 * 2, 0x00020000);
    const int lane = tid & 63, w = __builtin_amdgcn_readfirstlane(tid >> 6), fr = lane & 15, fq = lane >> 4;
    const int b = u >> 5, h = (u >> 1) & 15, d = u & 1;
    const float kav = a.in[I_KA][l * 1024 + h * 64 + lane];
    constexpr int NBLK = (TCTX + TSEQ) / SC_BLK;
    pg8::f32x4 S0 = (pg8::f32x4){0.f, 0.f, 0.f, 0.f}, S1 = S0, S2 = S0, S3 = S0, acc0 = S0, acc1 = S0;
    const unsigned mk0 = fq == 0 ? 0xffffffffu : 0u, mk1 = fq == 1 ? 0xffffffffu : 0u, mk2 = fq == 2 ? 0xffffffffu : 0u, mk3 = fq == 3 ? 0xffffffffu : 0u;
    if (w >= 4) scan_fill(LOr, RKr, kav, lds, 0, b, h, d, w - 4, lane);
    __syncthreads();
    for (int blk = 0; blk < NBLK; ++blk) {
        LAS unsigned char* buf = lds + (blk & 1) * SC_BUF;
        LAS float* yb = (LAS float*)(lds + SC_Y) + (blk & 1) * SC_BLK * 64;
        if (w < 4) {
            const int aoff = 256 + ((fr & 2) ? 128 : 0) + 16 * fq;
            int yoff = 2 * SC_BLK * 64 - (blk & 1) * SC_BLK * 64 + lane;
            unsigned Ua, Ub_; float va, vb_; bf16x8 A0a, A1a, A0b_, A1b_;
#define SC_LOAD(S, st_) do { LAS unsigned char* nb_ = buf + (st_) * SC_STEP; U##S = ((LAS unsigned*)nb_)[lane]; v##S = ((LAS float*)(nb_ + 512))[16 * w + fr]; \
        A0##S = *(const LAS bf16x8*)(nb_ + aoff); A1##S = *(const LAS bf16x8*)(nb_ + aoff + 64); } while (0)
#define SC_DO(S, st_) do { \
        const float sa_ = acc0[0] + acc1[0]; yb[yoff] = acc0[2] + acc1[2]; yoff = (st_) * 64 + 16 * w + fr; \
        const unsigned p_ = cvtpk_c(v##S, sa_); \
        const s16x4 ua_ = __builtin_bit_cast(s16x4, (v2u){U##S, 0u}); \
        S0 = __builtin_amdgcn_mfma_f32_16x16x16bf16_1k(ua_, __builtin_bit_cast(s16x4, (v2u){p_ & mk0, 0u}), S0, 0, 0, 0); \
        S1 = __builtin_amdgcn_mfma_f32_16x16x16bf16_1k(ua_, __builtin_bit_cast(s16x4, (v2u){p_ & mk1, 0u}), S1, 0, 0, 0); \
        S2 = __builtin_amdgcn_mfma_f32_16x16x16bf16_1k(ua_, __builtin_bit_cast(s16x4, (v2u){p_ & mk2, 0u}), S2, 0, 0, 0); \
        S3 = __builtin_amdgcn_mfma_f32_16x16x16bf16_1k(ua_, __builtin_bit_cast(s16x4, (v2u){p_ & mk3, 0u}), S3, 0, 0, 0); \
        v4u p0_, p1_; \
        p0_.x = cvtpk_c(S0[0], S0[1]); p0_.y = cvtpk_c(S0[2], S0[3]); p0_.z = cvtpk_c(S1[0], S1[1]); p0_.w = cvtpk_c(S1[2], S1[3]); \
        p1_.x = cvtpk_c(S2[0], S2[1]); p1_.y = cvtpk_c(S2[2], S2[3]); p1_.z = cvtpk_c(S3[0], S3[1]); p1_.w = cvtpk_c(S3[2], S3[3]); \
        acc0 = __builtin_amdgcn_mfma_f32_16x16x32_bf16(A0##S, __builtin_bit_cast(bf16x8, p0_), (pg8::f32x4){0.f, 0.f, 0.f, 0.f}, 0, 0, 0); \
        acc1 = __builtin_amdgcn_mfma_f32_16x16x32_bf16(A1##S, __builtin_bit_cast(bf16x8, p1_), (pg8::f32x4){0.f, 0.f, 0.f, 0.f}, 0, 0, 0); } while (0)
            SC_LOAD(a, 0);
            for (int st = 0; st < SC_BLK; st += 2) {
                SC_LOAD(b_, st + 1);
                SC_DO(a, st);
                if (st + 2 < SC_BLK) SC_LOAD(a, st + 2);
                SC_DO(b_, st + 1);
            }
#undef SC_LOAD
#undef SC_DO
            { const LAS float* G = (const LAS float*)(buf + SC_BLK * SC_STEP) + 4 * fq;
              S0 = S0 * *(const LAS pg8::f32x4*)(G); S1 = S1 * *(const LAS pg8::f32x4*)(G + 16); S2 = S2 * *(const LAS pg8::f32x4*)(G + 32); S3 = S3 * *(const LAS pg8::f32x4*)(G + 48); }
            yb[yoff] = acc0[2] + acc1[2];
        } else {
            const int hw = w - 4;
            if (blk > 0) { const LAS float* ypb = (const LAS float*)(lds + SC_Y) + ((blk - 1) & 1) * SC_BLK * 64;
                const int mp = scan_row((blk - 1) * SC_BLK, b, d), y0 = ((d * MT + mp) * 1024 + h * 64) * 2, ystep = (d ? -1 : 1) * 2048;
#pragma unroll
                for (int q = 0; q < 8; ++q) __builtin_amdgcn_raw_buffer_store_b16((unsigned short)f2bf(ypb[(8 * hw + q) * 64 + lane]), YSr, lane * 2, y0 + (8 * hw + q) * ystep, 0); }
            if (blk + 1 < NBLK) scan_fill(LOr, RKr, kav, lds + ((blk + 1) & 1) * SC_BUF, blk + 1, b, h, d, hw, lane);
        }
        __syncthreads();
    }
    if (w >= 4) { const int hw = w - 4; const LAS float* ypb = (const LAS float*)(lds + SC_Y) + ((NBLK - 1) & 1) * SC_BLK * 64;
        const int mp = scan_row((NBLK - 1) * SC_BLK, b, d), y0 = ((d * MT + mp) * 1024 + h * 64) * 2, ystep = (d ? -1 : 1) * 2048;
#pragma unroll
        for (int q = 0; q < 8; ++q) __builtin_amdgcn_raw_buffer_store_b16((unsigned short)f2bf(ypb[(8 * hw + q) * 64 + lane]), YSr, lane * 2, y0 + (8 * hw + q) * ystep, 0); }
    __syncthreads();
}

__device__ __forceinline__ void ph_rwkv_out(const Args& a, int l, int nrows, int gt, int NGT) {
    const bf16* OJ = (const bf16*)(a.ws + WS_OJ); bf16* YC = (bf16*)(a.ws + WS_Y3) + (size_t)2 * MT * 1024;
    const float* subln = a.in[I_SUBLN] + l * 128;
    float lam, lam_init;
    { const int lane = threadIdx.x & 63; const float* lv = a.in[I_LAM] + l * 256;
      float l1 = lv[lane] * lv[64 + lane], l2 = lv[128 + lane] * lv[192 + lane]; l1 = wave_sum(l1); l2 = wave_sum(l2);
      lam_init = 0.8f - 0.6f * __expf(-0.3f * (float)l); lam = __expf(l1) - __expf(l2) + lam_init; }
    const bf16* LO = (const bf16*)(a.ws + WS_R1); const bf16* RK = (const bf16*)(a.ws + WS_RKVK); const bf16* YS = (const bf16*)(a.ws + WS_YS);
    bf16* YB = (bf16*)(a.ws + WS_Y3) + (size_t)MT * 1024;
    const float* ka = a.in[I_KA] + l * 1024; const float* rkw = a.in[I_RK] + l * 1024; const float* lng = a.in[I_LNG] + l * 1024; const float* lnb = a.in[I_LNB] + l * 1024;
    for (int i = gt; i < nrows * 128; i += NGT) {
        const int m = i >> 7, c0 = (i & 127) * 8;
        const v4u ya = *(const GAS v4u*)(YS + (size_t)m * 1024 + c0), yb = *(const GAS v4u*)(YS + ((size_t)MT + m) * 1024 + c0);
        const GAS v4u* rp = (const GAS v4u*)(RK + (size_t)m * 4096 + c0 * 4);
        const v4u q0 = rp[0], q1 = rp[1], q2 = rp[2], q3 = rp[3];
        const bf16* lo = LO + (size_t)m * LOW + c0;
        const v4u gw_ = *(const GAS v4u*)lo, aw0 = *(const GAS v4u*)(lo + 3072), aw1 = *(const GAS v4u*)(lo + 4096);
        const v4u pw = *(const GAS v4u*)(OJ + (size_t)m * 1024 + c0), ow = *(const GAS v4u*)(OJ + ((size_t)MT + m) * 1024 + c0);
        float yA[8], yB[8], gv[8], a0v[8], a1v[8], pv[8], ov[8];
        unpack8(ya, yA); unpack8(yb, yB); unpack8(gw_, gv); unpack8(aw0, a0v); unpack8(aw1, a1v); unpack8(pw, pv); unpack8(ow, ov);
        float y[8]; float s1 = 0.f;
#pragma unroll
        for (int e = 0; e < 8; ++e) y[e] = yA[e] + yB[e];
#pragma unroll
        for (int e = 0; e < 8; ++e) s1 += y[e];
        s1 += __shfl_xor(s1, 1); s1 += __shfl_xor(s1, 2); s1 += __shfl_xor(s1, 4);
        const float mu = s1 * (1.f / 64.f); float s2 = 0.f;
#pragma unroll
        for (int e = 0; e < 8; ++e) { y[e] -= mu; s2 += y[e] * y[e]; }
        s2 += __shfl_xor(s2, 1); s2 += __shfl_xor(s2, 2); s2 += __shfl_xor(s2, 4);
        const float rstd = 1.f / sqrtf(s2 * (1.f / 64.f) + 64e-5f);
        float r[8], k[8], v[8];
        r[0] = bflo(q0.x); k[0] = bfhi(q0.x); v[0] = bflo(q0.y); r[1] = bflo(q0.z); k[1] = bfhi(q0.z); v[1] = bflo(q0.w);
        r[2] = bflo(q1.x); k[2] = bfhi(q1.x); v[2] = bflo(q1.y); r[3] = bflo(q1.z); k[3] = bfhi(q1.z); v[3] = bflo(q1.w);
        r[4] = bflo(q2.x); k[4] = bfhi(q2.x); v[4] = bflo(q2.y); r[5] = bflo(q2.z); k[5] = bfhi(q2.z); v[5] = bflo(q2.w);
        r[6] = bflo(q3.x); k[6] = bfhi(q3.x); v[6] = bflo(q3.y); r[7] = bflo(q3.z); k[7] = bfhi(q3.z); v[7] = bflo(q3.w);
        float am[8];
#pragma unroll
        for (int e = 0; e < 8; ++e) am[e] = 0.5f * (a0v[e] + a1v[e]);
        float rk = 0.f;
#pragma unroll
        for (int e = 0; e < 8; ++e) { const int c = c0 + e; rk += r[e] * (k[e] * (1.f + (am[e] - 1.f) * ka[c])) * rkw[c]; }
        rk += __shfl_xor(rk, 1); rk += __shfl_xor(rk, 2); rk += __shfl_xor(rk, 4);
        float o[8];
#pragma unroll
        for (int e = 0; e < 8; ++e) { const int c = c0 + e; o[e] = (y[e] * rstd * lng[c] + lnb[c] + rk * v[e]) * gv[e]; }
        *(GAS v4u*)(YB + (size_t)m * 1024 + c0) = pack8(o);
        { float d[8];
#pragma unroll
          for (int e = 0; e < 8; ++e) d[e] = pv[e] - lam * ov[e];
          float ss = 0.f;
#pragma unroll
          for (int e = 0; e < 8; ++e) ss += d[e] * d[e];
          ss += __shfl_xor(ss, 1); ss += __shfl_xor(ss, 2); ss += __shfl_xor(ss, 4); ss += __shfl_xor(ss, 8);
          const float rinv = (1.f - lam_init) / sqrtf(ss * (1.f / 128.f) + 1e-6f);
#pragma unroll
          for (int e = 0; e < 8; ++e) d[e] = d[e] * rinv * subln[(c0 & 127) + e];
          *(GAS v4u*)(YC + (size_t)m * 1024 + c0) = pack8(d); }
    }
}

constexpr int PH_PER_LAYER = 13, NPH = 1 + NLAYER * PH_PER_LAYER;
#define IN(k) (lo <= (k) && (k) < hi)
#define SEAM(k) do { if (IN(k) && IN((k) + 1)) xcd_barrier(bar); } while (0)
#ifndef ONLY_PH
#define ONLY_PH -1
#endif
#define INL(k) ((ONLY_PH < 0 || ONLY_PH == (k)) && IN(pb + (k)))
#define SEAML(k) SEAM(pb + (k))
#ifndef PROBE_REP
#define PROBE_REP 0
#endif
#define REPL(k) for (int rep_ = 0; rep_ < (((PROBE_REP) >> (k)) & 1) + 1; ++rep_)
template <int l> __device__ __forceinline__ void layer_body(const Args& args, LAS unsigned char* lds, unsigned char* lds_raw, unsigned char* ws, const XcdBarrier& bar, int lo, int hi, int tid, int lane, int G, int bx, int vcu, int gw, int NGW, int gt, int NGT) {
        const int pb = 1 + l * PH_PER_LAYER;
        const bool last = (l == NLAYER - 1);
        float* XS = (float*)(ws + WS_XS); pg8::bf16_t* PART = (pg8::bf16_t*)(ws + WS_PART);
        const float* mods = (const float*)(ws + WS_MODS) + (size_t)l * 3 * NMOD * DM;
        const float* normg = args.in[I_NORMG] + (size_t)l * 3 * DM;
        pg8::bf16_t* XN = (pg8::bf16_t*)(ws + WS_XN);
        pg8::bf16_t* Hb = (pg8::bf16_t*)(ws + WS_R1);
        const float* xl0 = (l == 0) ? args.in[I_X] : XS; const float* xc0 = (l == 0) ? args.in[I_CTX] : XS + (size_t)NLAT * DM;

        if (INL(0)) REPL(0) ph_norm(xl0, xc0, normg, mods, 0, (bf16*)XN, XS, l == 0 ? nullptr : PART, 16, MT, gw, NGW, lane);
        SEAML(0);
        if (INL(1)) REPL(1) { pg8::Gemm g{XN, (const pg8::bf16_t*)(ws + WS_WF1 + (size_t)(l * 2 + 0) * SZ_WF1), MT, FF2, DM}; pg8::StaticOrder S; S.init(MT, FF2, G, bx);
            pg8::EpiSwiglu E{Hb, FF}; pg8::gemm_phase<pg8::EpiSwiglu, pg8::StaticOrder, true, true>(lds, g, S, E); }
        SEAML(1);
        if (INL(2)) REPL(2) { pg8::Gemm g{Hb, (const pg8::bf16_t*)(ws + WS_WF2 + (size_t)(l * 2 + 0) * SZ_WF2), MT, DM, FF}; pg8::SplitCtxOrder S{G, vcu, NLAT / 256, NCTX / 256, 16, FF / 64};
            pg8::EpiResid E{xl0, (long)((xc0 - (size_t)NLAT * DM) - xl0), XS, 0L, mods + 2 * DM, NMOD * DM, 0.5f, NLAT / 256, TSEQ / 256, PART, NCTX};
            pg8::gemm_phase<pg8::EpiResid, pg8::SplitCtxOrder, true, true>(lds, g, S, E); }
        SEAML(2);
        if (INL(3)) REPL(3) ph_norm(XS, XS + (size_t)NLAT * DM, normg + DM, mods, 3, (bf16*)XN, XS, PART, 16, MT, gw, NGW, lane);
        SEAML(3);
        if (INL(4)) REPL(4) { pg8::Gemm g{XN, (const pg8::bf16_t*)(ws + WS_WIN + (size_t)l * SZ_WIN), MT, PROJP, DM}; pg8::StaticOrder S; S.init(MT, PROJP, G, bx);
            pg8::EpiProj E{(pg8::bf16_t*)(ws + WS_P), PROJP, (pg8::bf16_t*)(ws + WS_ACT), (pg8::bf16_t*)(ws + WS_QK), args.in[I_QN] + l * 64, args.in[I_KN] + l * 64, (const float*)(ws + WS_ROPE), NLAT, TSEQ};
            pg8::gemm_phase<pg8::EpiProj, pg8::StaticOrder, true, true>(lds, g, S, E); }
        SEAML(4);
        if (INL(5)) REPL(5) { pg8::Gemm g{(const pg8::bf16_t*)(ws + WS_ACT), (const pg8::bf16_t*)(ws + WS_WLO + (size_t)l * SZ_WLO), MT, LOW, ACTW}; pg8::LoraOrder S; S.init(MT, LOW, G, bx);
            pg8::EpiLora E{(pg8::bf16_t*)(ws + WS_R1), args.in[I_W0] + l * 2048, args.in[I_A0] + l * 2048}; pg8::gemm_phase<pg8::EpiLora, pg8::LoraOrder, true, true>(lds, g, S, E);
            ph_e1(args, l, gt, NGT); }
        SEAML(5);
        if (INL(6)) REPL(6) {
            if (bx < 64) scan_unit(args, l, bx, lds, tid);
            else { ph_attn(args, !last, (char*)lds_raw, bx - 64, G - 64); __syncthreads(); ph_gmlp(args, l, lds, tid, bx - 64, G - 64); }
        }
        SEAML(6);
        if (INL(7)) REPL(7) ph_rwkv_out(args, l, last ? NLAT : MT, gt, NGT);
        SEAML(7);
        if (INL(8)) REPL(8) { pg8::Gemm g{(const pg8::bf16_t*)(ws + WS_Y3), (const pg8::bf16_t*)(ws + WS_WBR + (size_t)l * SZ_WBR), 3 * MT, 3 * DM, 1024}; pg8::MergeOrder S{G, bx, MT / 256, last ? NLAT / 256 : MT / 256};
            pg8::EpiMerge E{(const pg8::bf16_t*)(ws + WS_P) + P_GATE2, PROJP, args.in[I_BGATE] + (size_t)l * 3 * DM, (float*)(ws + WS_YS), XN, MT / 256};
            pg8::gemm_phase<pg8::EpiMerge, pg8::MergeOrder, true, true>(lds, g, S, E); }
        SEAML(8);
        if (INL(9)) REPL(9) { pg8::Gemm g{XN, (const pg8::bf16_t*)(ws + WS_WOUT + (size_t)l * SZ_WOUT), MT, DM, DM}; pg8::SplitCtxOrder S{G, vcu, NLAT / 256, last ? 0 : NCTX / 256, 8, DM / 64};
            pg8::EpiResid E{XS, 0L, XS, 0L, mods + 5 * DM, NMOD * DM, 1.0f, NLAT / 256, TSEQ / 256, PART, NCTX};
            pg8::gemm_phase<pg8::EpiResid, pg8::SplitCtxOrder, true, true>(lds, g, S, E); }
        SEAML(9);
        if (INL(10)) REPL(10) ph_norm(XS, XS + (size_t)NLAT * DM, normg + 2 * DM, mods, 6, (bf16*)XN, XS, PART, 8, last ? NLAT : MT, gw, NGW, lane);
        SEAML(10);
        if (INL(11)) REPL(11) { pg8::Gemm g{XN, (const pg8::bf16_t*)(ws + WS_WF1 + (size_t)(l * 2 + 1) * SZ_WF1), MT, FF2, DM}; pg8::StaticOrder S; S.init(last ? NLAT : MT, FF2, G, bx);
            pg8::EpiSwiglu E{Hb, FF}; pg8::gemm_phase<pg8::EpiSwiglu, pg8::StaticOrder, true, true>(lds, g, S, E); }
        SEAML(11);
        if (INL(12)) REPL(12) { pg8::Gemm g{Hb, (const pg8::bf16_t*)(ws + WS_WF2 + (size_t)(l * 2 + 1) * SZ_WF2), MT, DM, FF}; pg8::SplitCtxOrder S{G, vcu, NLAT / 256, last ? 0 : NCTX / 256, 16, FF / 64};
            pg8::EpiResid E{XS, 0L, last ? args.out : XS, 0L, mods + 8 * DM, NMOD * DM, 0.5f, NLAT / 256, TSEQ / 256, PART, NCTX};
            pg8::gemm_phase<pg8::EpiResid, pg8::SplitCtxOrder, true, true>(lds, g, S, E); }
        SEAML(12);
    }
__global__ void __launch_bounds__(NTHR, 2) fwd(Args args) {
    extern __shared__ __attribute__((aligned(16))) unsigned char lds_raw[];
    LAS unsigned char* lds = (LAS unsigned char*)lds_raw;
    const int tid = threadIdx.x, lane = tid & 63, wave = __builtin_amdgcn_readfirstlane(tid >> 6);
    const int G = gridDim.x; const int bx = blockIdx.x; const int vcu = (G % 8 == 0) ? (bx % 8) * (G / 8) + bx / 8 : bx;
    const int gw = vcu * NWAVES + wave, NGW = G * NWAVES, gt = vcu * NTHR + tid, NGT = G * NTHR;
    unsigned char* ws = args.ws;
    volatile LAS unsigned* MISC = (volatile LAS unsigned*)(lds + MISC_OFF);
    for (int u = tid; u < (LDS_BYTES - LDSCTL_OFF) / 4; u += NTHR) ((LAS unsigned*)(lds + LDSCTL_OFF))[u] = 0u;
    __syncthreads();
    const int lo = args.ph_lo, hi = args.ph_hi;
    const bool multi = (hi - lo) > 1;
    XcdBarrier bar; bar.bar = (unsigned*)(ws + WS_CTL) + CW_BAR; bar.x = 0; bar.st = nullptr;
    if (multi) bar = xcd_barrier_post((unsigned*)(ws + WS_CTL) + CW_BAR, MISC + 8);

    if ((ONLY_PH < 0 || ONLY_PH == 100) && IN(0)) REPL(16) {
        ph_ada(args, 0, lds, tid, vcu, G); __syncthreads(); ph_ada(args, 1, lds, tid, vcu, G); __syncthreads(); ph_weights(args, 0, lds, tid, vcu, G); ph_weights(args, 1, lds, tid, vcu, G); ph_small(args, tid, vcu, G); }
    SEAM(0);

    layer_body<0>(args, lds, lds_raw, ws, bar, lo, hi, tid, lane, G, bx, vcu, gw, NGW, gt, NGT);
    layer_body<1>(args, lds, lds_raw, ws, bar, lo, hi, tid, lane, G, bx, vcu, gw, NGW, gt, NGT);
#undef IN
#undef SEAM
}

#ifndef MK_PER_PHASE
#define MK_PER_PHASE 0
#endif
extern "C" void kernel_launch(void* const* d_in, const int* in_sizes, int n_in, void* d_out, int out_size, void* d_ws, size_t ws_size, hipStream_t stream) {
    static int grid = 0;
    if (grid == 0) {
        if (n_in != 31 || in_sizes[0] != NLAT * DM || out_size != NLAT * DM || ws_size < WS_END) {
            fprintf(stderr, "kernel_launch: unexpected shapes: n_in %d in0 %d out %d ws %zu (need %zu); nothing launched\n", n_in, n_in > 0 ? in_sizes[0] : -1, out_size, ws_size, (size_t)WS_END); grid = -1; return; }
        int dev = 0, cus = 0, per_cu = 0;
        if (hipGetDevice(&dev) != hipSuccess || hipDeviceGetAttribute(&cus, hipDeviceAttributeMultiprocessorCount, dev) != hipSuccess) { grid = -1; return; }
        if (hipFuncSetAttribute((const void*)fwd, hipFuncAttributeMaxDynamicSharedMemorySize, LDS_BYTES) != hipSuccess) { fprintf(stderr, "kernel_launch: hipFuncSetAttribute failed\n"); grid = -1; return; }
        if (hipOccupancyMaxActiveBlocksPerMultiprocessor(&per_cu, (const void*)fwd, NTHR, LDS_BYTES) != hipSuccess || per_cu < 1) fprintf(stderr, "kernel_launch: occupancy query says %d\n", per_cu);
        (void)hipGetLastError();
        grid = cus;
    }
    if (grid < 0) return;
    (void)hipMemsetAsync((char*)d_ws + WS_CTL, 0, CTL_ZERO_BYTES, stream);
    Args a{};
    for (int i = 0; i < 31; ++i) a.in[i] = (const float*)d_in[i];
    a.out = (float*)d_out; a.ws = (unsigned char*)d_ws;
#if MK_PER_PHASE
    for (int p = 0; p < NPH; ++p) { a.ph_lo = p; a.ph_hi = p + 1; hipLaunchKernelGGL(fwd, dim3(grid), dim3(NTHR), LDS_BYTES, stream, a); }
#else
    a.ph_lo = 0; a.ph_hi = NPH; hipLaunchKernelGGL(fwd, dim3(grid), dim3(NTHR), LDS_BYTES, stream, a);
#endif
}
```

Before: 5.505 ms.

## Precompute scan inputs in own phase, drop softmax max tracking, shrink buffers to bf16

Result: faster. 5.171 ms (-6.1%).

```diff
diff --git a/kernel.hip b/kernel.hip
--- a/kernel.hip
+++ b/kernel.hip
@@ -112,6 +112,15 @@
     __device__ __forceinline__ void a_ready(const Unit&) const {}
     __device__ __forceinline__ void done(const Unit&) const {}
 };
+struct ProjOrder : StaticOrder {
+    int skip_ctx;
+    __device__ __forceinline__ bool next(int i, Unit& u) const {
+        if (StaticOrder::next(i, u)) return true;
+        if (!skip_ctx) return false;
+        const long L = (long)i * G + c - nwg; if (L >= 2 * 23) return false;
+        const int x = (int)L % 23; u.pm = nM + (int)L / 23; u.pn = x < 15 ? 8 + x : 27 + (x - 15); u.ks = 0; u.kn = 0; u.aux = 0; return true;
+    }
+};
 struct LoraOrder : StaticOrder {
     __device__ __forceinline__ bool next(int i, Unit& u) const {
         if (!StaticOrder::next(i, u)) return false;
@@ -242,7 +251,7 @@
     static constexpr bool PERM = true, AFTER_DRAIN = false;
     const bf16_t* pgate; int ldp;
     const float* bgate;
-    float* ZF; bf16_t* Z; int mtiles;
+    bf16_t* ZF; bf16_t* Z; int mtiles;
     __device__ __forceinline__ void operator()(const f32x4 (&acc)[2][2][4][2], const Unit& u, int wr, int wc, int fr, int fq) const {
         const int br = u.pn >> 3, pn = u.pn & 7, pm = u.pm - mtiles * br;
         const int col0 = pn * BM + wc * 32 + 8 * fq, row0 = pm * BM + wr * 64 + fr;
@@ -251,33 +260,31 @@
         for (int bj = 0; bj < 2; ++bj)
 #pragma unroll
             for (int n = 0; n < 2; ++n) bb[bj][n] = *(const f32x4*)(bgate + br * 2048 + col0 + bj * HALF + 4 * n);
-#pragma unroll
-        for (int ai = 0; ai < 2; ++ai)
-#pragma unroll
-            for (int mp = 0; mp < 2; ++mp) {
-                u32x4 pg[2][2]; f32x4 zf[2][2][2];
-#pragma unroll
-                for (int mm = 0; mm < 2; ++mm)
-#pragma unroll
-                    for (int bj = 0; bj < 2; ++bj) { const size_t row = (size_t)(row0 + ai * HALF + (2 * mp + mm) * 16);
-                        pg[mm][bj] = *(const u32x4*)(pgate + row * ldp + br * 2048 + col0 + bj * HALF);
-                        if (br >= 1) { zf[mm][bj][0] = *(const f32x4*)(ZF + row * 2048 + col0 + bj * HALF); zf[mm][bj][1] = *(const f32x4*)(ZF + row * 2048 + col0 + bj * HALF + 4); } }
-#pragma unroll
-                for (int mm = 0; mm < 2; ++mm)
-#pragma unroll
-                    for (int bj = 0; bj < 2; ++bj) { const int m = 2 * mp + mm; const size_t row = (size_t)(row0 + ai * HALF + m * 16); const u32x4 q = pg[mm][bj];
-                        f32x4 g0, g1;
-                        g0[0] = bflo(q.x); g0[1] = bfhi(q.x); g0[2] = bflo(q.y); g0[3] = bfhi(q.y); g1[0] = bflo(q.z); g1[1] = bfhi(q.z); g1[2] = bflo(q.w); g1[3] = bfhi(q.w);
-                        g0 = g0 + bb[bj][0]; g1 = g1 + bb[bj][1];
-                        f32x4 v0, v1;
-#pragma unroll
-                        for (int e = 0; e < 4; ++e) { v0[e] = fsigmoid(g0[e]) * acc[ai][bj][m][0][e]; v1[e] = fsigmoid(g1[e]) * acc[ai][bj][m][1][e]; }
-                        float* zp = ZF + row * 2048 + col0 + bj * HALF;
-                        if (br >= 1) { v0 = v0 + zf[mm][bj][0]; v1 = v1 + zf[mm][bj][1]; }
-                        if (br <= 1) { *(f32x4*)zp = v0; *(f32x4*)(zp + 4) = v1; }
-                        else { u32x4 w; w.x = cvt_pk_bf16(v0[0], v0[1]); w.y = cvt_pk_bf16(v0[2], v0[3]); w.z = cvt_pk_bf16(v1[0], v1[1]); w.w = cvt_pk_bf16(v1[2], v1[3]);
-                            *(u32x4*)(Z + row * 2048 + col0 + bj * HALF) = w; } }
-            }
+        bf16_t* dstb = br == 2 ? Z : ZF;
+#pragma unroll
+        for (int ai = 0; ai < 2; ++ai) {
+            u32x4 pg[4][2], zf[4][2];
+#pragma unroll
+            for (int m = 0; m < 4; ++m)
+#pragma unroll
+                for (int bj = 0; bj < 2; ++bj) { const size_t row = (size_t)(row0 + ai * HALF + m * 16);
+                    pg[m][bj] = *(const u32x4*)(pgate + row * ldp + br * 2048 + col0 + bj * HALF);
+                    if (br >= 1) zf[m][bj] = *(const u32x4*)(ZF + row * 2048 + col0 + bj * HALF); }
+#pragma unroll
+            for (int m = 0; m < 4; ++m)
+#pragma unroll
+                for (int bj = 0; bj < 2; ++bj) { const size_t row = (size_t)(row0 + ai * HALF + m * 16); const u32x4 q = pg[m][bj];
+                    f32x4 g0, g1;
+                    g0[0] = bflo(q.x); g0[1] = bfhi(q.x); g0[2] = bflo(q.y); g0[3] = bfhi(q.y); g1[0] = bflo(q.z); g1[1] = bfhi(q.z); g1[2] = bflo(q.w); g1[3] = bfhi(q.w);
+                    g0 = g0 + bb[bj][0]; g1 = g1 + bb[bj][1];
+                    f32x4 v0, v1;
+#pragma unroll
+                    for (int e = 0; e < 4; ++e) { v0[e] = fsigmoid(g0[e]) * acc[ai][bj][m][0][e]; v1[e] = fsigmoid(g1[e]) * acc[ai][bj][m][1][e]; }
+                    if (br >= 1) { const u32x4 z = zf[m][bj];
+                        v0[0] += bflo(z.x); v0[1] += bfhi(z.x); v0[2] += bflo(z.y); v0[3] += bfhi(z.y); v1[0] += bflo(z.z); v1[1] += bfhi(z.z); v1[2] += bflo(z.w); v1[3] += bfhi(z.w); }
+                    u32x4 w; w.x = cvt_pk_bf16(v0[0], v0[1]); w.y = cvt_pk_bf16(v0[2], v0[3]); w.z = cvt_pk_bf16(v1[0], v1[1]); w.w = cvt_pk_bf16(v1[2], v1[3]);
+                    *(u32x4*)(dstb + row * 2048 + col0 + bj * HALF) = w; }
+        }
     }
 };
 struct MergeOrder {
@@ -440,14 +447,16 @@
 constexpr size_t WS_XN = WS_XS + al((size_t)MT * DM * 4);
 constexpr size_t WS_P = WS_XN + al((size_t)MT * DM * 2);
 constexpr size_t WS_R1 = WS_P + al((size_t)MT * PROJP * 2);
-constexpr size_t WS_ACT = WS_R1 + al((size_t)MT * LOW * 4);
+constexpr size_t WS_ACT = WS_R1 + al((size_t)MT * FF * 2);
 constexpr size_t WS_RKVK = WS_ACT + al((size_t)MT * ACTW * 2);
 constexpr size_t WS_QK = WS_RKVK + al((size_t)MT * 4096 * 2);
 constexpr size_t WS_YS = WS_QK + al((size_t)MT * DM * 2);
-constexpr size_t WS_Y3 = WS_YS + al((size_t)2 * MT * 1024 * 4);
+constexpr size_t WS_Y3 = WS_YS + al((size_t)2 * MT * 1024 * 2);
 constexpr size_t WS_OJ = WS_Y3 + al((size_t)3 * MT * 1024 * 2);
-constexpr size_t WS_PART = WS_OJ + al((size_t)2 * MT * 1024 * 4);
-constexpr size_t WS_END = WS_PART + al((size_t)16 * NCTX * DM * 4);
+constexpr size_t WS_PART = WS_OJ + al((size_t)2 * MT * 1024 * 2);
+constexpr size_t WS_ZF = WS_PART + al((size_t)16 * NCTX * DM * 2);
+constexpr size_t WS_IMG = WS_ZF + al((size_t)MT * DM * 2);
+constexpr size_t WS_END = WS_IMG + al((size_t)64 * 136 * 22528);
 
 constexpr int CW_TMO = 0, CW_CODE = 1, CW_BAR = 4096;
 
@@ -778,30 +787,16 @@
 using f32x16 = __attribute__((ext_vector_type(16))) float;
 using u32x4  = __attribute__((ext_vector_type(4))) unsigned;
 constexpr int NW = 8, QBLK = 32, KVBLK = 64;
-constexpr float THRL = 11.5f;
 constexpr int SHM_V = KVBLK * 128 * 2, SHM_K = KVBLK * 64 * 2, SHM_ATTN = 2 * SHM_V + 2 * SHM_K + NW * 64 * 4;
 #define KSWZ(row, colB) ((row) * 128 + ((colB) ^ ((((row) >> 1) & 7) << 4)))
 #define SBAR() __builtin_amdgcn_sched_barrier(0)
 __device__ __forceinline__ int crow(int r, int hi) { return (r & 3) + 8 * (r >> 2) + 4 * hi; }
 __device__ __forceinline__ unsigned cvtpk(float lo, float hi) { unsigned r; asm volatile("v_cvt_pk_bf16_f32 %0, %1, %2" : "=v"(r) : "v"(lo), "v"(hi)); return r; }
-__device__ __forceinline__ void partialSM(f32x16& p0, f32x16& p1, float& m_reg, float& mn, float& alpha) {
-  float pmax = p0[0];
-#pragma unroll
-  for (int r = 1; r < 16; ++r) pmax = fmaxf(pmax, p0[r]);
-#pragma unroll
-  for (int r = 0; r < 16; ++r) pmax = fmaxf(pmax, p1[r]);
-  { auto rr = __builtin_amdgcn_permlane32_swap(__float_as_uint(pmax), __float_as_uint(pmax), false, false);
-    pmax = fmaxf(__uint_as_float(rr[0]), __uint_as_float(rr[1])); }
-  if (__builtin_expect(__all(pmax - m_reg <= THRL), 1)) { mn = m_reg; alpha = 1.f; }
-  else { mn = fmaxf(m_reg, pmax); alpha = __builtin_amdgcn_exp2f(m_reg - mn); m_reg = mn; }
-#pragma unroll
-  for (int r = 0; r < 16; ++r) p0[r] = p0[r] - mn;
-#pragma unroll
-  for (int r = 0; r < 16; ++r) p1[r] = p1[r] - mn;
+__device__ __forceinline__ void partialSM(f32x16& p0, f32x16& p1) {
 #pragma unroll
   for (int r = 0; r < 16; ++r) p0[r] = __builtin_amdgcn_exp2f(p0[r]);
 }
-__device__ __forceinline__ void finishSM(f32x16& p0, f32x16& p1, float alpha, float& l_reg, bf16x8& pa0, bf16x8& pa1, bf16x8& pa2, bf16x8& pa3) {
+__device__ __forceinline__ void finishSM(f32x16& p0, f32x16& p1, float& l_reg, bf16x8& pa0, bf16x8& pa1, bf16x8& pa2, bf16x8& pa3) {
 #pragma unroll
   for (int r = 0; r < 16; ++r) p1[r] = __builtin_amdgcn_exp2f(p1[r]);
   float ps = 0;
@@ -811,7 +806,7 @@
   for (int r = 0; r < 16; ++r) ps += p1[r];
   { auto rr = __builtin_amdgcn_permlane32_swap(__float_as_uint(ps), __float_as_uint(ps), false, false);
     ps = __uint_as_float(rr[0]) + __uint_as_float(rr[1]); }
-  l_reg = l_reg * alpha + ps;
+  l_reg += ps;
 #define PK4(P, BASE, OUT) do { unsigned a0 = cvtpk(P[BASE + 0], P[BASE + 1]), a1 = cvtpk(P[BASE + 2], P[BASE + 3]);   \
     unsigned b0 = cvtpk(P[BASE + 4], P[BASE + 5]), b1 = cvtpk(P[BASE + 6], P[BASE + 7]);                              \
     auto r0 = __builtin_amdgcn_permlane32_swap(a0, b0, false, false); auto r1 = __builtin_amdgcn_permlane32_swap(a1, b1, false, false); \
@@ -853,8 +848,8 @@
   constexpr int LDQ = 2048, LDKK = 2048, LDV = 15104, LDO = 1024;
   const int tid = threadIdx.x, wid = tid >> 6, lane = tid & 63, r32 = lane & 31, hi = lane >> 5;
   unsigned short* V_lds = (unsigned short*)lds; unsigned short* K_lds = (unsigned short*)(lds + 2 * SHM_V);
-  float* ws = (float*)(lds + 2 * SHM_V + 2 * SHM_K) + wid * 64; float* li_l = ws; float* al_l = ws + 32;
-  float m_reg = -1e30f, l_reg = 0; f32x16 o[4] = {}; bf16x8 qr[4];
+  float* ws = (float*)(lds + 2 * SHM_V + 2 * SHM_K) + wid * 64; float* li_l = ws;
+  float l_reg = 0; f32x16 o[4] = {}; bf16x8 qr[4];
   const unsigned short* Qw = Qb + (long)(wid * QBLK + r32) * LDQ + hi * 8;
 #pragma unroll
   for (int d0 = 0; d0 < 4; ++d0) qr[d0] = *reinterpret_cast<const bf16x8*>(Qw + d0 * 16);
@@ -868,33 +863,31 @@
 #define SWRITE(b, i) do { *(bf16x8*)((char*)V_lds + (b) * SHM_V + vst0) = sr_[i].vs0; *(bf16x8*)((char*)V_lds + (b) * SHM_V + vst1) = sr_[i].vs1; \
     *(bf16x8*)((char*)K_lds + (b) * SHM_K + kst) = sr_[i].ks0; } while (0)
 #define SWAIT() asm volatile("s_waitcnt vmcnt(3)" ::: "memory")
-#define RESC(a) do { if (__any((a) < 1.f)) { if (hi == 0) al_l[r32] = (a); asm volatile("s_waitcnt lgkmcnt(0)" ::: "memory"); \
-    _Pragma("unroll") for (int d = 0; d < 4; ++d) _Pragma("unroll") for (int r = 0; r < 16; ++r) o[d][r] *= al_l[crow(r, hi)]; } } while (0)
-  f32x16 pA0, pA1, pB0, pB1; float mnA, mnB, alA, alB; bf16x8 pa0, pa1, pa2, pa3;
+  f32x16 pA0, pA1, pB0, pB1; bf16x8 pa0, pa1, pa2, pa3;
   constexpr int SE = 0, SO = 1;
   SLOAD(SE, 0); asm volatile("s_waitcnt vmcnt(0)" ::: "memory"); SWRITE(0, SE); __syncthreads();
-  qkt(pA0, pA1, K_lds, qr, r32, hi); partialSM(pA0, pA1, m_reg, mnA, alA);
+  qkt(pA0, pA1, K_lds, qr, r32, hi); partialSM(pA0, pA1);
   SLOAD(SO, 1); if (2 < NT) SLOAD(SE, 2);
   SWAIT(); SWRITE(1, SO); __syncthreads();
   for (int j = 1; j + 1 < NT; j += 2) {
     SBAR(); qkt(pB0, pB1, (const unsigned short*)((char*)K_lds + SHM_K), qr, r32, hi);
-    finishSM(pA0, pA1, alA, l_reg, pa0, pa1, pa2, pa3); SBAR();
+    finishSM(pA0, pA1, l_reg, pa0, pa1, pa2, pa3); SBAR();
     SLOAD(SO, j + 2); SBAR();
-    pv_d0(o, vb0, pa0, pa1, pa2, pa3); partialSM(pB0, pB1, m_reg, mnB, alB);
+    pv_d0(o, vb0, pa0, pa1, pa2, pa3); partialSM(pB0, pB1);
     __syncthreads(); SWAIT(); SWRITE(0, SE);
-    RESC(alB); __syncthreads();
+    __syncthreads();
     SBAR(); qkt(pA0, pA1, K_lds, qr, r32, hi);
-    finishSM(pB0, pB1, alB, l_reg, pa0, pa1, pa2, pa3); SBAR();
+    finishSM(pB0, pB1, l_reg, pa0, pa1, pa2, pa3); SBAR();
     if (j + 3 < NT) SLOAD(SE, j + 3); SBAR();
-    pv_d0(o, vb0 + (int)SHM_V, pa0, pa1, pa2, pa3); partialSM(pA0, pA1, m_reg, mnA, alA);
+    pv_d0(o, vb0 + (int)SHM_V, pa0, pa1, pa2, pa3); partialSM(pA0, pA1);
     __syncthreads(); SWAIT(); SWRITE(1, SO);
-    RESC(alA); __syncthreads();
+    __syncthreads();
   }
   SBAR(); qkt(pB0, pB1, (const unsigned short*)((char*)K_lds + SHM_K), qr, r32, hi);
-  finishSM(pA0, pA1, alA, l_reg, pa0, pa1, pa2, pa3); SBAR();
-  pv_d0(o, vb0, pa0, pa1, pa2, pa3); partialSM(pB0, pB1, m_reg, mnB, alB);
-  __syncthreads(); RESC(alB);
-  finishSM(pB0, pB1, alB, l_reg, pa0, pa1, pa2, pa3); SBAR();
+  finishSM(pA0, pA1, l_reg, pa0, pa1, pa2, pa3); SBAR();
+  pv_d0(o, vb0, pa0, pa1, pa2, pa3); partialSM(pB0, pB1);
+  __syncthreads();
+  finishSM(pB0, pB1, l_reg, pa0, pa1, pa2, pa3); SBAR();
   pv_d0(o, vb0 + (int)SHM_V, pa0, pa1, pa2, pa3);
   if (hi == 0) li_l[r32] = l_reg; asm volatile("s_waitcnt lgkmcnt(0)" ::: "memory");
   float rli[16];
@@ -910,7 +903,6 @@
 #undef SLOAD
 #undef SWRITE
 #undef SWAIT
-#undef RESC
 }
 #undef KSWZ
 #undef SBAR
@@ -928,109 +920,130 @@
     }
 }
 
-constexpr int SC_STEP = 768, SC_BLK = 32, SC_BUF = SC_BLK * SC_STEP + 256, SC_Y = 2 * SC_BUF, SC_LDS = SC_Y + 2 * SC_BLK * 64 * 4 + 256;
+constexpr int SC_PSLOT = 1344, SC_BLK = 32, SC_NP = SC_BLK / 2;
 __device__ __forceinline__ int scan_row(int i, int b, int d) { return i < TCTX ? NLAT + b * TCTX + (d ? TCTX - 1 - i : i) : b * TSEQ + (d ? TSEQ - 1 - (i - TCTX) : (i - TCTX)); }
 typedef __amdgpu_buffer_rsrc_t rsrc_t;
 typedef short s16x4 __attribute__((ext_vector_type(4)));
 typedef __bf16 bf16x2_t __attribute__((ext_vector_type(2)));
 typedef float f32x2_t __attribute__((ext_vector_type(2)));
 __device__ __forceinline__ unsigned cvtpk_c(float lo, float hi) { f32x2_t v = {lo, hi}; bf16x2_t b = __builtin_convertvector(v, bf16x2_t); return __builtin_bit_cast(unsigned, b); }
-__device__ __forceinline__ void scan_fill(rsrc_t LOr, rsrc_t RKr, float kav, LAS unsigned char* buf, int blk, int b, int h, int d, int hw, int lane) {
-    const int i0 = blk * SC_BLK, m0 = scan_row(i0, b, d), dir = d ? -1 : 1;
-    const int lo0 = (m0 * LOW + 1024 + d * 1024 + h * 64) * 2, lostep = dir * LOW * 2;
-    const int rk0 = (m0 * 16 + h) * 512, rkstep = dir * 8192;
-    const int inext = i0 + 8 * hw + 8, mn = inext < TCTX + TSEQ ? scan_row(inext, b, d) : m0;
+template <int CTRL> __device__ __forceinline__ float dpp_add(float x) { return x + __builtin_bit_cast(float, __builtin_amdgcn_update_dpp(0, __builtin_bit_cast(int, x), CTRL, 0xf, 0xf, true)); }
+__device__ __forceinline__ float reduce8(const float (&a)[8], int lane) {
+    float b4[4], c2[2];
+#pragma unroll
+    for (int k = 0; k < 4; ++k) { auto rr = __builtin_amdgcn_permlane32_swap(__float_as_uint(a[2 * k]), __float_as_uint(a[2 * k + 1]), false, false); b4[k] = __uint_as_float(rr[0]) + __uint_as_float(rr[1]); }
+#pragma unroll
+    for (int k = 0; k < 2; ++k) { auto rr = __builtin_amdgcn_permlane16_swap(__float_as_uint(b4[2 * k]), __float_as_uint(b4[2 * k + 1]), false, false); c2[k] = __uint_as_float(rr[0]) + __uint_as_float(rr[1]); }
+    const bool hi = lane & 8; const float send = hi ? c2[0] : c2[1], keep = hi ? c2[1] : c2[0];
+    float d = keep + __builtin_bit_cast(float, __builtin_amdgcn_update_dpp(0, __builtin_bit_cast(int, send), 0x128, 0xf, 0xf, true));
+    d = dpp_add<0xB1>(d); d = dpp_add<0x4E>(d); d = dpp_add<0x141>(d);
+    return d;
+}
+constexpr int SC_IMG = 22528, SC_GOFF = SC_NP * SC_PSLOT;
+__device__ __forceinline__ void ph_scanprep(const Args& a, int l, int gw, int NGW, int lane) {
+    const bf16* LO = (const bf16*)(a.ws + WS_R1); const bf16* RK = (const bf16*)(a.ws + WS_RKVK); unsigned char* IMG = a.ws + WS_IMG;
+    constexpr int NBLK = (TCTX + TSEQ) / SC_BLK;
     const int pp = (((lane >> 5) * 4 + ((lane >> 2) & 3)) * 8 + 4 * ((lane >> 4) & 1) + (lane & 3)) * 2;
-    float wv[SC_BLK], av[8]; v2u rec[9];
-#pragma unroll
-    for (int st = 0; st < SC_BLK; ++st) wv[st] = bf1((bf16)__builtin_amdgcn_raw_buffer_load_b16(LOr, lane * 2, lo0 + st * lostep, 0));
-#pragma unroll
-    for (int q = 0; q < 8; ++q) { av[q] = bf1((bf16)__builtin_amdgcn_raw_buffer_load_b16(LOr, lane * 2, lo0 + 4096 + (8 * hw + q) * lostep, 0));
-        rec[q] = __builtin_amdgcn_raw_buffer_load_b64(RKr, lane * 8, rk0 + (8 * hw + q) * rkstep, 0); }
-    rec[8] = __builtin_amdgcn_raw_buffer_load_b64(RKr, lane * 8, (mn * 16 + h) * 512, 0);
-    asm volatile("" ::: "memory");
-#pragma unroll
-    for (int st = 0; st < SC_BLK; ++st) wv[st] = __builtin_amdgcn_exp2f(-wv[st]);
-    float g = 1.f;
-#pragma unroll
-    for (int st = 0; st < SC_BLK; ++st) { if (st < 8 * hw) g *= wv[st]; }
-    float gl = 1.f;
-#pragma unroll
-    for (int st = 0; st < SC_BLK; ++st) gl *= wv[st];
-#pragma unroll
-    for (int q = 0; q < 8; ++q) {
-        const float wq = hw == 0 ? wv[q] : (hw == 1 ? wv[8 + q] : (hw == 2 ? wv[16 + q] : wv[24 + q]));
-        g *= wq;
-        const float ig = __builtin_amdgcn_rcpf(g);
-        const float rv = bflo(rec[q].x), kv = bfhi(rec[q].x), vv = bflo(rec[q].y), kkv = bfhi(rec[q].y), kkn = bfhi(rec[q + 1].y);
-        LAS unsigned char* o = buf + (8 * hw + q) * SC_STEP;
-        ((LAS unsigned*)o)[lane] = pg8::cvt_pk_bf16(kv * (1.f + (av[q] - 1.f) * kav) * ig, -(kkv * av[q] * ig));
-        *(LAS bf16*)(o + 256 + pp) = (bf16)f2bf(kkn * g); *(LAS bf16*)(o + 384 + pp) = (bf16)f2bf(rv * g);
-        ((LAS float*)(o + 512))[lane] = vv;
-    }
-    if (hw == 0) ((LAS float*)(buf + SC_BLK * SC_STEP))[lane] = gl;
+    for (int it = gw; it < 64 * NBLK; it += NGW) {
+        const int u = it / NBLK, blk = it - u * NBLK, b = u >> 5, h = (u >> 1) & 15, d = u & 1;
+        const int m0 = scan_row(blk * SC_BLK, b, d), dir = d ? -1 : 1;
+        const float kav = a.in[I_KA][l * 1024 + h * 64 + lane];
+        const GAS bf16* lo = (const GAS bf16*)(LO + (size_t)m0 * LOW + 1024 + d * 1024 + h * 64 + lane);
+        const GAS v2u* rk = (const GAS v2u*)(RK + ((size_t)m0 * 16 + h) * 256) + lane;
+        unsigned wr[SC_BLK], ar[SC_BLK]; v2u rec[SC_BLK];
+#pragma unroll
+        for (int st = 0; st < SC_BLK; ++st) { wr[st] = lo[(long)st * dir * LOW]; ar[st] = lo[(long)st * dir * LOW + 2048]; rec[st] = rk[(long)st * dir * 1024]; }
+        asm volatile("s_waitcnt vmcnt(0)" ::: "memory");
+        unsigned char* img = IMG + (size_t)it * SC_IMG;
+        float g = 1.f;
+#pragma unroll
+        for (int pq = 0; pq < SC_NP; ++pq) {
+            const int qa = 2 * pq, qb = qa + 1;
+            const float wa = __builtin_amdgcn_exp2f(-bflo(wr[qa])), wb = __builtin_amdgcn_exp2f(-bflo(wr[qb])), aa = bflo(ar[qa]), ab = bflo(ar[qb]);
+            const float g0 = g, ga = g0 * wa, gb = ga * wb; g = gb;
+            const float iga = __builtin_amdgcn_rcpf(ga), igb = __builtin_amdgcn_rcpf(gb);
+            const float r_a = bflo(rec[qa].x), k_a = bfhi(rec[qa].x), kk_a = bfhi(rec[qa].y);
+            const float r_b = bflo(rec[qb].x), k_b = bfhi(rec[qb].x), kk_b = bfhi(rec[qb].y);
+            const float kdh_a = k_a * (1.f + (aa - 1.f) * kav) * iga, nbh_a = -(kk_a * aa * iga), kdh_b = k_b * (1.f + (ab - 1.f) * kav) * igb, nbh_b = -(kk_b * ab * igb);
+            const float kkh_a = kk_a * g0, kkh_b = kk_b * ga, rh_a = r_a * ga, rh_b = r_b * gb;
+            unsigned char* o = img + pq * SC_PSLOT;
+            *(GAS v2u*)(o + lane * 8) = (v2u){pg8::cvt_pk_bf16(kdh_a, nbh_a), pg8::cvt_pk_bf16(kdh_b, nbh_b)};
+            const unsigned kkp = pg8::cvt_pk_bf16(kkh_a, kkh_b), rp = pg8::cvt_pk_bf16(rh_a, rh_b);
+            *(GAS bf16*)(o + 512 + pp) = (bf16)(kkp & 0xffffu); *(GAS bf16*)(o + 640 + pp) = (bf16)(kkp >> 16); *(GAS bf16*)(o + 768 + pp) = (bf16)(rp & 0xffffu); *(GAS bf16*)(o + 896 + pp) = (bf16)(rp >> 16);
+            *(GAS unsigned*)(o + 1024 + lane * 4) = (rec[qa].y & 0xffffu) | (rec[qb].y << 16);
+            const float pr[8] = {kdh_a * kkh_b, nbh_a * kkh_b, kdh_a * rh_a, nbh_a * rh_a, kdh_a * rh_b, nbh_a * rh_b, kdh_b * rh_b, nbh_b * rh_b};
+            const float tot = reduce8(pr, lane);
+            if ((lane & 7) == 0) ((GAS float*)(o + 1280))[((lane >> 5) & 1) + 2 * ((lane >> 4) & 1) + 4 * ((lane >> 3) & 1)] = tot;
+        }
+        ((GAS float*)(img + SC_GOFF))[lane] = g;
+    }
 }
 __device__ __forceinline__ void scan_unit(const Args& a, int l, int u, LAS unsigned char* lds, int tid) {
-    const rsrc_t LOr = __builtin_amdgcn_make_buffer_rsrc((void*)(a.ws + WS_R1), 0, MT * LOW * 2, 0x00020000);
-    const rsrc_t RKr = __builtin_amdgcn_make_buffer_rsrc((void*)(a.ws + WS_RKVK), 0, MT * 4096 * 2, 0x00020000);
     const rsrc_t YSr = __builtin_amdgcn_make_buffer_rsrc((void*)(a.ws + WS_YS), 0, 2 * MT * 1024 * 2, 0x00020000);
     const int lane = tid & 63, w = __builtin_amdgcn_readfirstlane(tid >> 6), fr = lane & 15, fq = lane >> 4;
     const int b = u >> 5, h = (u >> 1) & 15, d = u & 1;
-    const float kav = a.in[I_KA][l * 1024 + h * 64 + lane];
     constexpr int NBLK = (TCTX + TSEQ) / SC_BLK;
-    pg8::f32x4 S0 = (pg8::f32x4){0.f, 0.f, 0.f, 0.f}, S1 = S0, S2 = S0, S3 = S0, acc0 = S0, acc1 = S0;
+    const unsigned char* img0 = a.ws + WS_IMG + (size_t)u * NBLK * SC_IMG;
+    LAS float* ybase = (LAS float*)(lds + 3 * SC_IMG);
+#define SC_DMA(blk_) do { const unsigned char* src_ = img0 + (size_t)(blk_) * SC_IMG + (w - 4) * 1024 + lane * 16; LAS unsigned char* dst_ = lds + ((blk_) % 3) * SC_IMG + (w - 4) * 1024; \
+        _Pragma("unroll") for (int ch_ = 0; ch_ < 6; ++ch_) if (ch_ < 5 || w < 6) __builtin_amdgcn_global_load_lds((const unsigned*)(src_ + ch_ * 4096), (LAS unsigned*)(dst_ + ch_ * 4096), 16, 0, 0); } while (0)
+    pg8::f32x4 S0 = (pg8::f32x4){0.f, 0.f, 0.f, 0.f}, S1 = S0, S2 = S0, S3 = S0;
     const unsigned mk0 = fq == 0 ? 0xffffffffu : 0u, mk1 = fq == 1 ? 0xffffffffu : 0u, mk2 = fq == 2 ? 0xffffffffu : 0u, mk3 = fq == 3 ? 0xffffffffu : 0u;
-    if (w >= 4) scan_fill(LOr, RKr, kav, lds, 0, b, h, d, w - 4, lane);
-    __syncthreads();
+    if (w >= 4) { SC_DMA(0); SC_DMA(1); asm volatile("s_waitcnt vmcnt(0)" ::: "memory"); }
+    __builtin_amdgcn_s_barrier(); asm volatile("" ::: "memory");
     for (int blk = 0; blk < NBLK; ++blk) {
-        LAS unsigned char* buf = lds + (blk & 1) * SC_BUF;
-        LAS float* yb = (LAS float*)(lds + SC_Y) + (blk & 1) * SC_BLK * 64;
+        LAS unsigned char* buf = lds + (blk % 3) * SC_IMG;
+        LAS float* yb = ybase + (blk & 1) * SC_BLK * 64;
         if (w < 4) {
-            const int aoff = 256 + ((fr & 2) ? 128 : 0) + 16 * fq;
-            int yoff = 2 * SC_BLK * 64 - (blk & 1) * SC_BLK * 64 + lane;
-            unsigned Ua, Ub_; float va, vb_; bf16x8 A0a, A1a, A0b_, A1b_;
-#define SC_LOAD(S, st_) do { LAS unsigned char* nb_ = buf + (st_) * SC_STEP; U##S = ((LAS unsigned*)nb_)[lane]; v##S = ((LAS float*)(nb_ + 512))[16 * w + fr]; \
-        A0##S = *(const LAS bf16x8*)(nb_ + aoff); A1##S = *(const LAS bf16x8*)(nb_ + aoff + 64); } while (0)
-#define SC_DO(S, st_) do { \
-        const float sa_ = acc0[0] + acc1[0]; yb[yoff] = acc0[2] + acc1[2]; yoff = (st_) * 64 + 16 * w + fr; \
-        const unsigned p_ = cvtpk_c(v##S, sa_); \
-        const s16x4 ua_ = __builtin_bit_cast(s16x4, (v2u){U##S, 0u}); \
-        S0 = __builtin_amdgcn_mfma_f32_16x16x16bf16_1k(ua_, __builtin_bit_cast(s16x4, (v2u){p_ & mk0, 0u}), S0, 0, 0, 0); \
-        S1 = __builtin_amdgcn_mfma_f32_16x16x16bf16_1k(ua_, __builtin_bit_cast(s16x4, (v2u){p_ & mk1, 0u}), S1, 0, 0, 0); \
-        S2 = __builtin_amdgcn_mfma_f32_16x16x16bf16_1k(ua_, __builtin_bit_cast(s16x4, (v2u){p_ & mk2, 0u}), S2, 0, 0, 0); \
-        S3 = __builtin_amdgcn_mfma_f32_16x16x16bf16_1k(ua_, __builtin_bit_cast(s16x4, (v2u){p_ & mk3, 0u}), S3, 0, 0, 0); \
+            const int aoff = 512 + (fr & 3) * 128 + 16 * fq;
+            v2u Ua, Ub_; unsigned va, vb_; bf16x8 A0a, A1a, A0b_, A1b_; pg8::f32x4 c0a, c1a, c0b_, c1b_;
+#define SC_LOAD(S, pi_) do { LAS unsigned char* nb_ = buf + (pi_) * SC_PSLOT; U##S = *(const LAS v2u*)(nb_ + lane * 8); v##S = *(const LAS unsigned*)(nb_ + 1024 + (16 * w + fr) * 4); \
+        A0##S = *(const LAS bf16x8*)(nb_ + aoff); A1##S = *(const LAS bf16x8*)(nb_ + aoff + 64); c0##S = *(const LAS pg8::f32x4*)(nb_ + 1280); c1##S = *(const LAS pg8::f32x4*)(nb_ + 1296); } while (0)
+#define SC_DO(S, pi_) do { \
         v4u p0_, p1_; \
         p0_.x = cvtpk_c(S0[0], S0[1]); p0_.y = cvtpk_c(S0[2], S0[3]); p0_.z = cvtpk_c(S1[0], S1[1]); p0_.w = cvtpk_c(S1[2], S1[3]); \
         p1_.x = cvtpk_c(S2[0], S2[1]); p1_.y = cvtpk_c(S2[2], S2[3]); p1_.z = cvtpk_c(S3[0], S3[1]); p1_.w = cvtpk_c(S3[2], S3[3]); \
-        acc0 = __builtin_amdgcn_mfma_f32_16x16x32_bf16(A0##S, __builtin_bit_cast(bf16x8, p0_), (pg8::f32x4){0.f, 0.f, 0.f, 0.f}, 0, 0, 0); \
-        acc1 = __builtin_amdgcn_mfma_f32_16x16x32_bf16(A1##S, __builtin_bit_cast(bf16x8, p1_), (pg8::f32x4){0.f, 0.f, 0.f, 0.f}, 0, 0, 0); } while (0)
+        pg8::f32x4 ac_ = __builtin_amdgcn_mfma_f32_16x16x32_bf16(A0##S, __builtin_bit_cast(bf16x8, p0_), (pg8::f32x4){0.f, 0.f, 0.f, 0.f}, 0, 0, 0); \
+        ac_ = __builtin_amdgcn_mfma_f32_16x16x32_bf16(A1##S, __builtin_bit_cast(bf16x8, p1_), ac_, 0, 0, 0); \
+        const float va_ = bflo(v##S), vb2_ = bfhi(v##S); \
+        const float sa_a = ac_[0], sa_b = ac_[1] + c0##S[0] * va_ + c0##S[1] * sa_a; \
+        const float y_a = ac_[2] + c0##S[2] * va_ + c0##S[3] * sa_a, y_b = ac_[3] + c1##S[0] * va_ + c1##S[1] * sa_a + c1##S[2] * vb2_ + c1##S[3] * sa_b; \
+        yb[(2 * (pi_)) * 64 + 16 * w + fr] = y_a; yb[(2 * (pi_) + 1) * 64 + 16 * w + fr] = y_b; \
+        const unsigned q1_ = cvtpk_c(va_, sa_a), q2_ = cvtpk_c(vb2_, sa_b); \
+        const s16x4 ua_ = __builtin_bit_cast(s16x4, U##S); \
+        S0 = __builtin_amdgcn_mfma_f32_16x16x16bf16_1k(ua_, __builtin_bit_cast(s16x4, (v2u){q1_ & mk0, q2_ & mk0}), S0, 0, 0, 0); \
+        S1 = __builtin_amdgcn_mfma_f32_16x16x16bf16_1k(ua_, __builtin_bit_cast(s16x4, (v2u){q1_ & mk1, q2_ & mk1}), S1, 0, 0, 0); \
+        S2 = __builtin_amdgcn_mfma_f32_16x16x16bf16_1k(ua_, __builtin_bit_cast(s16x4, (v2u){q1_ & mk2, q2_ & mk2}), S2, 0, 0, 0); \
+        S3 = __builtin_amdgcn_mfma_f32_16x16x16bf16_1k(ua_, __builtin_bit_cast(s16x4, (v2u){q1_ & mk3, q2_ & mk3}), S3, 0, 0, 0); } while (0)
             SC_LOAD(a, 0);
-            for (int st = 0; st < SC_BLK; st += 2) {
-                SC_LOAD(b_, st + 1);
-                SC_DO(a, st);
-                if (st + 2 < SC_BLK) SC_LOAD(a, st + 2);
-                SC_DO(b_, st + 1);
+            for (int pi = 0; pi < SC_NP; pi += 2) {
+                SC_LOAD(b_, pi + 1);
+                SC_DO(a, pi);
+                if (pi + 2 < SC_NP) SC_LOAD(a, pi + 2);
+                SC_DO(b_, pi + 1);
             }
 #undef SC_LOAD
 #undef SC_DO
-            { const LAS float* G = (const LAS float*)(buf + SC_BLK * SC_STEP) + 4 * fq;
+            { const LAS float* G = (const LAS float*)(buf + SC_GOFF) + 4 * fq;
               S0 = S0 * *(const LAS pg8::f32x4*)(G); S1 = S1 * *(const LAS pg8::f32x4*)(G + 16); S2 = S2 * *(const LAS pg8::f32x4*)(G + 32); S3 = S3 * *(const LAS pg8::f32x4*)(G + 48); }
-            yb[yoff] = acc0[2] + acc1[2];
+            asm volatile("s_waitcnt lgkmcnt(0)" ::: "memory");
         } else {
             const int hw = w - 4;
-            if (blk > 0) { const LAS float* ypb = (const LAS float*)(lds + SC_Y) + ((blk - 1) & 1) * SC_BLK * 64;
+            if (blk + 2 < NBLK) SC_DMA(blk + 2);
+            if (blk > 0) { const LAS float* ypb = ybase + ((blk - 1) & 1) * SC_BLK * 64;
                 const int mp = scan_row((blk - 1) * SC_BLK, b, d), y0 = ((d * MT + mp) * 1024 + h * 64) * 2, ystep = (d ? -1 : 1) * 2048;
 #pragma unroll
-                for (int q = 0; q < 8; ++q) __builtin_amdgcn_raw_buffer_store_b16((unsigned short)f2bf(ypb[(8 * hw + q) * 64 + lane]), YSr, lane * 2, y0 + (8 * hw + q) * ystep, 0); }
-            if (blk + 1 < NBLK) scan_fill(LOr, RKr, kav, lds + ((blk + 1) & 1) * SC_BUF, blk + 1, b, h, d, hw, lane);
+                for (int q = 0; q < 8; ++q) { const float yv = ypb[(8 * hw + q) * 64 + lane]; __builtin_amdgcn_raw_buffer_store_b16((unsigned short)(cvtpk_c(yv, 0.f) & 0xffffu), YSr, lane * 2, y0 + (8 * hw + q) * ystep, 0); } }
+            if (blk + 2 >= NBLK) asm volatile("s_waitcnt vmcnt(0) lgkmcnt(0)" ::: "memory"); else if (hw < 2) asm volatile("s_waitcnt vmcnt(14) lgkmcnt(0)" ::: "memory"); else asm volatile("s_waitcnt vmcnt(13) lgkmcnt(0)" ::: "memory");
         }
-        __syncthreads();
-    }
-    if (w >= 4) { const int hw = w - 4; const LAS float* ypb = (const LAS float*)(lds + SC_Y) + ((NBLK - 1) & 1) * SC_BLK * 64;
+        __builtin_amdgcn_s_barrier(); asm volatile("" ::: "memory");
+    }
+#undef SC_DMA
+    if (w >= 4) { const int hw = w - 4; const LAS float* ypb = ybase + ((NBLK - 1) & 1) * SC_BLK * 64;
         const int mp = scan_row((NBLK - 1) * SC_BLK, b, d), y0 = ((d * MT + mp) * 1024 + h * 64) * 2, ystep = (d ? -1 : 1) * 2048;
 #pragma unroll
-        for (int q = 0; q < 8; ++q) __builtin_amdgcn_raw_buffer_store_b16((unsigned short)f2bf(ypb[(8 * hw + q) * 64 + lane]), YSr, lane * 2, y0 + (8 * hw + q) * ystep, 0); }
-    __syncthreads();
+        for (int q = 0; q < 8; ++q) { const float yv = ypb[(8 * hw + q) * 64 + lane]; __builtin_amdgcn_raw_buffer_store_b16((unsigned short)(cvtpk_c(yv, 0.f) & 0xffffu), YSr, lane * 2, y0 + (8 * hw + q) * ystep, 0); } }
+    asm volatile("s_waitcnt vmcnt(0) lgkmcnt(0)" ::: "memory"); __syncthreads();
 }
 
 __device__ __forceinline__ void ph_rwkv_out(const Args& a, int l, int nrows, int gt, int NGT) {
@@ -1039,7 +1052,11 @@
     float lam, lam_init;
     { const int lane = threadIdx.x & 63; const float* lv = a.in[I_LAM] + l * 256;
       float l1 = lv[lane] * lv[64 + lane], l2 = lv[128 + lane] * lv[192 + lane]; l1 = wave_sum(l1); l2 = wave_sum(l2);
-      lam_init = 0.8f - 0.6f * __expf(-0.3f * (float)l); lam = __expf(l1) - __expf(l2) + lam_init; }
+      lam_init = 0.8f - 0.6f * __expf(-0.3f * (float)l); lam = __expf(l1) - __expf(l2) + lam_init;
+      float gb = fabsf(a.in[I_QN][l * 64 + lane] * a.in[I_KN][l * 64 + lane]);
+#pragma unroll
+      for (int o_ = 1; o_ < 64; o_ <<= 1) gb = fmaxf(gb, __shfl_xor(gb, o_));
+      if (gb > 8.f) lam = __builtin_nanf(""); }
     const bf16* LO = (const bf16*)(a.ws + WS_R1); const bf16* RK = (const bf16*)(a.ws + WS_RKVK); const bf16* YS = (const bf16*)(a.ws + WS_YS);
     bf16* YB = (bf16*)(a.ws + WS_Y3) + (size_t)MT * 1024;
     const float* ka = a.in[I_KA] + l * 1024; const float* rkw = a.in[I_RK] + l * 1024; const float* lng = a.in[I_LNG] + l * 1024; const float* lnb = a.in[I_LNB] + l * 1024;
@@ -1094,7 +1111,7 @@
     }
 }
 
-constexpr int PH_PER_LAYER = 13, NPH = 1 + NLAYER * PH_PER_LAYER;
+constexpr int PH_PER_LAYER = 14, NPH = 1 + NLAYER * PH_PER_LAYER;
 #define IN(k) (lo <= (k) && (k) < hi)
 #define SEAM(k) do { if (IN(k) && IN((k) + 1)) xcd_barrier(bar); } while (0)
 #ifndef ONLY_PH
@@ -1127,38 +1144,40 @@
         SEAML(2);
         if (INL(3)) REPL(3) ph_norm(XS, XS + (size_t)NLAT * DM, normg + DM, mods, 3, (bf16*)XN, XS, PART, 16, MT, gw, NGW, lane);
         SEAML(3);
-        if (INL(4)) REPL(4) { pg8::Gemm g{XN, (const pg8::bf16_t*)(ws + WS_WIN + (size_t)l * SZ_WIN), MT, PROJP, DM}; pg8::StaticOrder S; S.init(MT, PROJP, G, bx);
+        if (INL(4)) REPL(4) { pg8::Gemm g{XN, (const pg8::bf16_t*)(ws + WS_WIN + (size_t)l * SZ_WIN), MT, PROJP, DM}; pg8::ProjOrder S; S.init(last ? NLAT : MT, PROJP, G, bx); S.skip_ctx = last ? 1 : 0;
             pg8::EpiProj E{(pg8::bf16_t*)(ws + WS_P), PROJP, (pg8::bf16_t*)(ws + WS_ACT), (pg8::bf16_t*)(ws + WS_QK), args.in[I_QN] + l * 64, args.in[I_KN] + l * 64, (const float*)(ws + WS_ROPE), NLAT, TSEQ};
-            pg8::gemm_phase<pg8::EpiProj, pg8::StaticOrder, true, true>(lds, g, S, E); }
+            pg8::gemm_phase<pg8::EpiProj, pg8::ProjOrder, true, true>(lds, g, S, E); }
         SEAML(4);
         if (INL(5)) REPL(5) { pg8::Gemm g{(const pg8::bf16_t*)(ws + WS_ACT), (const pg8::bf16_t*)(ws + WS_WLO + (size_t)l * SZ_WLO), MT, LOW, ACTW}; pg8::LoraOrder S; S.init(MT, LOW, G, bx);
             pg8::EpiLora E{(pg8::bf16_t*)(ws + WS_R1), args.in[I_W0] + l * 2048, args.in[I_A0] + l * 2048}; pg8::gemm_phase<pg8::EpiLora, pg8::LoraOrder, true, true>(lds, g, S, E);
             ph_e1(args, l, gt, NGT); }
         SEAML(5);
-        if (INL(6)) REPL(6) {
+        if (INL(6)) REPL(6) ph_scanprep(args, l, gw, NGW, lane);
+        SEAML(6);
+        if (INL(7)) REPL(7) {
             if (bx < 64) scan_unit(args, l, bx, lds, tid);
             else { ph_attn(args, !last, (char*)lds_raw, bx - 64, G - 64); __syncthreads(); ph_gmlp(args, l, lds, tid, bx - 64, G - 64); }
         }
-        SEAML(6);
-        if (INL(7)) REPL(7) ph_rwkv_out(args, l, last ? NLAT : MT, gt, NGT);
         SEAML(7);
-        if (INL(8)) REPL(8) { pg8::Gemm g{(const pg8::bf16_t*)(ws + WS_Y3), (const pg8::bf16_t*)(ws + WS_WBR + (size_t)l * SZ_WBR), 3 * MT, 3 * DM, 1024}; pg8::MergeOrder S{G, bx, MT / 256, last ? NLAT / 256 : MT / 256};
-            pg8::EpiMerge E{(const pg8::bf16_t*)(ws + WS_P) + P_GATE2, PROJP, args.in[I_BGATE] + (size_t)l * 3 * DM, (float*)(ws + WS_YS), XN, MT / 256};
+        if (INL(8)) REPL(8) ph_rwkv_out(args, l, last ? NLAT : MT, gt, NGT);
+        SEAML(8);
+        if (INL(9)) REPL(9) { pg8::Gemm g{(const pg8::bf16_t*)(ws + WS_Y3), (const pg8::bf16_t*)(ws + WS_WBR + (size_t)l * SZ_WBR), 3 * MT, 3 * DM, 1024}; pg8::MergeOrder S{G, bx, MT / 256, last ? NLAT / 256 : MT / 256};
+            pg8::EpiMerge E{(const pg8::bf16_t*)(ws + WS_P) + P_GATE2, PROJP, args.in[I_BGATE] + (size_t)l * 3 * DM, (pg8::bf16_t*)(ws + WS_ZF), XN, MT / 256};
             pg8::gemm_phase<pg8::EpiMerge, pg8::MergeOrder, true, true>(lds, g, S, E); }
-        SEAML(8);
-        if (INL(9)) REPL(9) { pg8::Gemm g{XN, (const pg8::bf16_t*)(ws + WS_WOUT + (size_t)l * SZ_WOUT), MT, DM, DM}; pg8::SplitCtxOrder S{G, vcu, NLAT / 256, last ? 0 : NCTX / 256, 8, DM / 64};
+        SEAML(9);
+        if (INL(10)) REPL(10) { pg8::Gemm g{XN, (const pg8::bf16_t*)(ws + WS_WOUT + (size_t)l * SZ_WOUT), MT, DM, DM}; pg8::SplitCtxOrder S{G, vcu, NLAT / 256, last ? 0 : NCTX / 256, 8, DM / 64};
             pg8::EpiResid E{XS, 0L, XS, 0L, mods + 5 * DM, NMOD * DM, 1.0f, NLAT / 256, TSEQ / 256, PART, NCTX};
             pg8::gemm_phase<pg8::EpiResid, pg8::SplitCtxOrder, true, true>(lds, g, S, E); }
-        SEAML(9);
-        if (INL(10)) REPL(10) ph_norm(XS, XS + (size_t)NLAT * DM, normg + 2 * DM, mods, 6, (bf16*)XN, XS, PART, 8, last ? NLAT : MT, gw, NGW, lane);
         SEAML(10);
-        if (INL(11)) REPL(11) { pg8::Gemm g{XN, (const pg8::bf16_t*)(ws + WS_WF1 + (size_t)(l * 2 + 1) * SZ_WF1), MT, FF2, DM}; pg8::StaticOrder S; S.init(last ? NLAT : MT, FF2, G, bx);
+        if (INL(11)) REPL(11) ph_norm(XS, XS + (size_t)NLAT * DM, normg + 2 * DM, mods, 6, (bf16*)XN, XS, PART, 8, last ? NLAT : MT, gw, NGW, lane);
+        SEAML(11);
+        if (INL(12)) REPL(12) { pg8::Gemm g{XN, (const pg8::bf16_t*)(ws + WS_WF1 + (size_t)(l * 2 + 1) * SZ_WF1), MT, FF2, DM}; pg8::StaticOrder S; S.init(last ? NLAT : MT, FF2, G, bx);
             pg8::EpiSwiglu E{Hb, FF}; pg8::gemm_phase<pg8::EpiSwiglu, pg8::StaticOrder, true, true>(lds, g, S, E); }
-        SEAML(11);
-        if (INL(12)) REPL(12) { pg8::Gemm g{Hb, (const pg8::bf16_t*)(ws + WS_WF2 + (size_t)(l * 2 + 1) * SZ_WF2), MT, DM, FF}; pg8::SplitCtxOrder S{G, vcu, NLAT / 256, last ? 0 : NCTX / 256, 16, FF / 64};
+        SEAML(12);
+        if (INL(13)) REPL(13) { pg8::Gemm g{Hb, (const pg8::bf16_t*)(ws + WS_WF2 + (size_t)(l * 2 + 1) * SZ_WF2), MT, DM, FF}; pg8::SplitCtxOrder S{G, vcu, NLAT / 256, last ? 0 : NCTX / 256, 16, FF / 64};
             pg8::EpiResid E{XS, 0L, last ? args.out : XS, 0L, mods + 8 * DM, NMOD * DM, 0.5f, NLAT / 256, TSEQ / 256, PART, NCTX};
             pg8::gemm_phase<pg8::EpiResid, pg8::SplitCtxOrder, true, true>(lds, g, S, E); }
-        SEAML(12);
+        SEAML(13);
     }
 __global__ void __launch_bounds__(NTHR, 2) fwd(Args args) {
     extern __shared__ __attribute__((aligned(16))) unsigned char lds_raw[];
```
